# Kernel optimization log

Measured on AMD Instinct MI355X. Metric: run time of the kernel, lower is better.

The kernel has to match this reference:

```python
"""Hybrid autoregressive decoder trunk with DEPTH identical layers. Each layer computes
  h = h + RMSNorm_post_mix(Mixer(RMSNorm_pre_mix(h)))
  h = h + RMSNorm_post_ffn(ConvGLU(RMSNorm_pre_ffn(h)))
Mixer: one combined input projection whose columns are split among
  A) sliding-window (128) grouped-query softmax attention with learned per-head sinks and
     partial rotary (first quarter of each head dim, theta 500000), computed in banded 128-blocks;
  B) gated DeltaNet (delta rule with per-head exponential decay), short causal depthwise conv
     on q/k/v, L2-normalised q/k, gated per-head RMSNorm output, chunked form (chunk 64);
  plus two per-channel sigmoid gate vectors (one per branch). Each branch is projected to
  D_MODEL, gated, summed, then passed through one output projection.
ConvGLU: combined up-projection -> causal depthwise conv (width 3) -> SiLU(gate) * up -> down.
Inputs: x (BATCH, SEQ, D_MODEL) f32; positions (BATCH, SEQ) int32; per-layer weights stacked
on a leading DEPTH axis. Output: (BATCH, SEQ, D_MODEL).
"""
import numpy as np
import jax, jax.numpy as jnp
from jax import lax

D_MODEL = 2048
BATCH = 8
SEQ = 4096
DEPTH = 4

ATTN_HEADS = 16
ATTN_KV_HEADS = 4
ATTN_GROUP = ATTN_HEADS // ATTN_KV_HEADS
ATTN_HEAD_DIM = 128
WINDOW = 128
ATTN_BLOCK = 128
ROPE_THETA = 500000.0
ROT_DIM = ATTN_HEAD_DIM // 4
DN_HEADS = 16
DN_KEY_DIM = 128
DN_VALUE_DIM = 128
DN_CONV = 4
DN_CHUNK = 64
D_FF = 11 * D_MODEL // 4
FFN_CONV = 3
EPS = 1e-6

ATTN_Q_W = ATTN_HEADS * ATTN_HEAD_DIM
ATTN_KV_W = ATTN_KV_HEADS * ATTN_HEAD_DIM
DN_K_W = DN_HEADS * DN_KEY_DIM
DN_V_W = DN_HEADS * DN_VALUE_DIM
DN_QKV_W = 2 * DN_K_W + DN_V_W
IN_SPLITS = (ATTN_Q_W, ATTN_KV_W, ATTN_KV_W, DN_QKV_W, DN_HEADS, DN_HEADS, DN_V_W, D_MODEL, D_MODEL)
IN_WIDTH = sum(IN_SPLITS)


def rms_norm(x, w):
    xf = x.astype(jnp.float32)
    y = xf * lax.rsqrt(jnp.mean(xf * xf, axis=-1, keepdims=True) + EPS)
    return (y * w.astype(jnp.float32)).astype(x.dtype)


def l2_norm(x):
    return x * lax.rsqrt(jnp.sum(x * x, axis=-1, keepdims=True) + EPS)


def causal_depthwise_conv(x, w):
    k_width = w.shape[0]
    s = x.shape[1]
    xp = jnp.pad(x, ((0, 0), (k_width - 1, 0), (0, 0)))
    y = xp[:, 0:s] * w[0]
    for j in range(1, k_width):
        y = y + xp[:, j:j + s] * w[j]
    return y


def rope_tables(positions):
    inv_freq = ROPE_THETA ** (-jnp.arange(0, ROT_DIM, 2, dtype=jnp.float32) / ROT_DIM)
    ang = positions.astype(jnp.float32)[..., None] * inv_freq
    return jnp.cos(ang)[:, :, None, :], jnp.sin(ang)[:, :, None, :]


def partial_rope(x, cos, sin):
    half = ROT_DIM // 2
    x1 = x[..., :half].astype(jnp.float32)
    x2 = x[..., half:ROT_DIM].astype(jnp.float32)
    r1 = (x1 * cos - x2 * sin).astype(x.dtype)
    r2 = (x2 * cos + x1 * sin).astype(x.dtype)
    return jnp.concatenate([r1, r2, x[..., ROT_DIM:]], axis=-1)


def sliding_window_attention(q, k, v, sinks):
    b, s = q.shape[0], q.shape[1]
    nb = s // ATTN_BLOCK
    qb = q.reshape(b, nb, ATTN_BLOCK, ATTN_KV_HEADS, ATTN_GROUP, ATTN_HEAD_DIM).transpose(1, 0, 2, 3, 4, 5)

    def band(t):
        tb = t.reshape(b, nb, ATTN_BLOCK, ATTN_KV_HEADS, ATTN_HEAD_DIM)
        prev = jnp.concatenate([jnp.zeros_like(tb[:, :1]), tb[:, :-1]], axis=1)
        return jnp.concatenate([prev, tb], axis=2).transpose(1, 0, 2, 3, 4)

    kb, vb = band(k), band(v)
    r = jnp.arange(ATTN_BLOCK)[:, None]
    c = jnp.arange(2 * ATTN_BLOCK)[None, :]
    dist = r + ATTN_BLOCK - c
    in_band = (dist >= 0) & (dist < WINDOW)
    sink = sinks.astype(jnp.float32).reshape(ATTN_KV_HEADS, ATTN_GROUP)[None, :, :, None, None]
    scale = ATTN_HEAD_DIM ** -0.5

    def one_block(args):
        qi, ki, vi, bi = args
        logits = jnp.einsum('bqkgd,bckd->bkgqc', qi, ki).astype(jnp.float32) * scale
        valid = in_band & ((bi * ATTN_BLOCK - ATTN_BLOCK + c) >= 0)
        logits = jnp.where(valid, logits, -jnp.inf)
        m = jnp.maximum(jnp.max(logits, axis=-1, keepdims=True), sink)
        p = jnp.exp(logits - m)
        denom = jnp.sum(p, axis=-1, keepdims=True) + jnp.exp(sink - m)
        return jnp.einsum('bkgqc,bckd->bqkgd', (p / denom).astype(vi.dtype), vi)

    out = lax.map(one_block, (qb, kb, vb, jnp.arange(nb)))
    return out.transpose(1, 0, 2, 3, 4, 5).reshape(b, s, ATTN_Q_W)


def gated_delta_rule(q, k, v, beta, g):
    b, s, h, _ = q.shape
    nc = s // DN_CHUNK
    q = l2_norm(q) * (DN_KEY_DIM ** -0.5)
    k = l2_norm(k)

    def chunks(t):
        return t.reshape(b, nc, DN_CHUNK, h, t.shape[-1]).transpose(0, 1, 3, 2, 4)

    q, k, v = chunks(q), chunks(k), chunks(v)
    beta = beta.reshape(b, nc, DN_CHUNK, h).transpose(0, 1, 3, 2)
    g = jnp.cumsum(g.reshape(b, nc, DN_CHUNK, h).transpose(0, 1, 3, 2), axis=-1)
    tri = jnp.tril(jnp.ones((DN_CHUNK, DN_CHUNK), dtype=bool))
    strict = jnp.tril(jnp.ones((DN_CHUNK, DN_CHUNK), dtype=bool), -1)
    decay = jnp.exp(jnp.where(tri, g[..., :, None] - g[..., None, :], -jnp.inf))
    kk = jnp.einsum('bnhid,bnhjd->bnhij', k, k)
    a_mat = jnp.where(strict, beta[..., :, None] * kk * decay, 0.0)
    eye = jnp.eye(DN_CHUNK, dtype=jnp.float32)
    t_inv = lax.linalg.triangular_solve(eye + a_mat, jnp.broadcast_to(eye, a_mat.shape),
                                        left_side=True, lower=True, unit_diagonal=True)
    u = jnp.einsum('bnhij,bnhjd->bnhid', t_inv, v * beta[..., None])
    w = jnp.einsum('bnhij,bnhjd->bnhid', t_inv, k * (beta * jnp.exp(g))[..., None])
    qk = jnp.where(tri, jnp.einsum('bnhid,bnhjd->bnhij', q, k) * decay, 0.0)

    def step(state, inp):
        qc, kc, uc, wc, gc, qkc = inp
        v_new = uc - jnp.einsum('bhcd,bhde->bhce', wc, state)
        o = (jnp.einsum('bhcd,bhde->bhce', qc * jnp.exp(gc)[..., None], state)
             + jnp.einsum('bhij,bhje->bhie', qkc, v_new))
        g_last = gc[..., -1]
        state = (state * jnp.exp(g_last)[..., None, None]
                 + jnp.einsum('bhcd,bhce->bhde', kc * jnp.exp(g_last[..., None] - gc)[..., None], v_new))
        return state, o

    xs = tuple(jnp.moveaxis(t, 1, 0) for t in (q, k, u, w, g, qk))
    state0 = jnp.zeros((b, h, DN_KEY_DIM, DN_VALUE_DIM), jnp.float32)
    _, o = lax.scan(step, state0, xs)
    return o.transpose(1, 0, 3, 2, 4).reshape(b, s, h, DN_VALUE_DIM)


def hybrid_mixer(xn, cos, sin, w_in, sinks, dn_conv_w, dn_a_log, dn_dt_bias, dn_norm_w,
                 w_branch_attn, w_branch_dn, w_out):
    b, s, _ = xn.shape
    proj = xn @ w_in
    idx = np.cumsum(IN_SPLITS)[:-1].tolist()
    q_a, k_a, v_a, qkv_d, b_d, a_d, z_d, g_a, g_d = jnp.split(proj, idx, axis=-1)

    q_a = partial_rope(q_a.reshape(b, s, ATTN_HEADS, ATTN_HEAD_DIM), cos, sin)
    k_a = partial_rope(k_a.reshape(b, s, ATTN_KV_HEADS, ATTN_HEAD_DIM), cos, sin)
    v_a = v_a.reshape(b, s, ATTN_KV_HEADS, ATTN_HEAD_DIM)
    o_a = sliding_window_attention(q_a, k_a, v_a, sinks)

    qkv_d = jax.nn.silu(causal_depthwise_conv(qkv_d, dn_conv_w)).astype(jnp.float32)
    q_d, k_d, v_d = jnp.split(qkv_d, [DN_K_W, 2 * DN_K_W], axis=-1)
    beta = jax.nn.sigmoid(b_d.astype(jnp.float32))
    g = -jnp.exp(dn_a_log.astype(jnp.float32)) * jax.nn.softplus(b_d.dtype.type(1) * a_d.astype(jnp.float32) + dn_dt_bias.astype(jnp.float32))
    o_d = gated_delta_rule(q_d.reshape(b, s, DN_HEADS, DN_KEY_DIM), k_d.reshape(b, s, DN_HEADS, DN_KEY_DIM),
                           v_d.reshape(b, s, DN_HEADS, DN_VALUE_DIM), beta, g)
    z = z_d.reshape(b, s, DN_HEADS, DN_VALUE_DIM).astype(jnp.float32)
    o_d = (o_d * lax.rsqrt(jnp.mean(o_d * o_d, axis=-1, keepdims=True) + EPS)
           * dn_norm_w.astype(jnp.float32) * jax.nn.silu(z))
    o_d = o_d.reshape(b, s, DN_V_W).astype(xn.dtype)

    y = jax.nn.sigmoid(g_a) * (o_a @ w_branch_attn) + jax.nn.sigmoid(g_d) * (o_d @ w_branch_dn)
    return y @ w_out


def conv_glu_ffn(xn, w_up, conv_w, conv_b, w_down):
    u = causal_depthwise_conv(xn @ w_up, conv_w) + conv_b
    gate, val = jnp.split(u, 2, axis=-1)
    return (jax.nn.silu(gate) * val) @ w_down


def setup_inputs(seed: int = 0) -> dict:
    key = jax.random.key(seed)
    ks = jax.random.split(key, 20)
    f32 = jnp.float32
    L, D = DEPTH, D_MODEL

    def normal(k, shape, scale):
        return jax.random.normal(k, shape, f32) * scale

    def gain(k, shape):
        return 1.0 + 0.02 * jax.random.normal(k, shape, f32)

    x = normal(ks[0], (BATCH, SEQ, D), 1.0)
    positions = (jax.random.randint(ks[1], (BATCH, 1), 0, 4096, dtype=jnp.int32)
                 + jnp.arange(SEQ, dtype=jnp.int32)[None, :])
    dt = jnp.exp(jax.random.uniform(ks[7], (L, DN_HEADS), f32, np.log(1e-3), np.log(1e-1)))
    return {
        "x": x,
        "positions": positions,
        "norm_mix_pre": gain(ks[2], (L, D)),
        "w_in": normal(ks[3], (L, D, IN_WIDTH), D ** -0.5),
        "attn_sinks": normal(ks[4], (L, ATTN_HEADS), 1.0),
        "dn_conv_w": normal(ks[5], (L, DN_CONV, DN_QKV_W), DN_CONV ** -0.5),
        "dn_a_log": jnp.log(jax.random.uniform(ks[6], (L, DN_HEADS), f32, 1.0, 16.0)),
        "dn_dt_bias": dt + jnp.log(-jnp.expm1(-dt)),
        "dn_norm_w": gain(ks[8], (L, DN_VALUE_DIM)),
        "w_branch_attn": normal(ks[9], (L, ATTN_Q_W, D), ATTN_Q_W ** -0.5),
        "w_branch_dn": normal(ks[10], (L, DN_V_W, D), DN_V_W ** -0.5),
        "w_out": normal(ks[11], (L, D, D), D ** -0.5),
        "norm_mix_post": gain(ks[12], (L, D)),
        "norm_ffn_pre": gain(ks[13], (L, D)),
        "w_ffn_up": normal(ks[14], (L, D, 2 * D_FF), D ** -0.5),
        "ffn_conv_w": normal(ks[15], (L, FFN_CONV, 2 * D_FF), FFN_CONV ** -0.5),
        "ffn_conv_b": normal(ks[16], (L, 2 * D_FF), 0.01),
        "w_ffn_down": normal(ks[17], (L, D_FF, D), D_FF ** -0.5),
        "norm_ffn_post": gain(ks[18], (L, D)),
    }


def reference(x, positions, norm_mix_pre, w_in, attn_sinks, dn_conv_w, dn_a_log, dn_dt_bias, dn_norm_w,
              w_branch_attn, w_branch_dn, w_out, norm_mix_post, norm_ffn_pre, w_ffn_up, ffn_conv_w,
              ffn_conv_b, w_ffn_down, norm_ffn_post):
    cos, sin = rope_tables(positions)
    h = x
    for l in range(DEPTH):
        xn = rms_norm(h, norm_mix_pre[l])
        mix = hybrid_mixer(xn, cos, sin, w_in[l], attn_sinks[l], dn_conv_w[l], dn_a_log[l], dn_dt_bias[l],
                           dn_norm_w[l], w_branch_attn[l], w_branch_dn[l], w_out[l])
        h = h + rms_norm(mix, norm_mix_post[l])
        xf = rms_norm(h, norm_ffn_pre[l])
        f = conv_glu_ffn(xf, w_ffn_up[l], ffn_conv_w[l], ffn_conv_b[l], w_ffn_down[l])
        h = h + rms_norm(f, norm_ffn_post[l])
    return h
```

## Files before the change

kernel.hip:

```cpp
#include <hip/hip_runtime.h>
#include <cstdio>
#include <cstdint>

#ifndef MK_ONE_LAUNCH
#define MK_ONE_LAUNCH 1
#endif

typedef __bf16 bf16x2n_t __attribute__((ext_vector_type(2)));
typedef float f32x2n_t __attribute__((ext_vector_type(2)));
__device__ __forceinline__ unsigned pk2(float lo, float hi) { f32x2n_t v = {lo, hi}; return __builtin_bit_cast(unsigned, __builtin_convertvector(v, bf16x2n_t)); }
__device__ __forceinline__ float bf_lo(unsigned w) { return __uint_as_float(w << 16); }
__device__ __forceinline__ float bf_hi(unsigned w) { return __uint_as_float(w & 0xffff0000u); }
__device__ __forceinline__ float bf1(unsigned short h) { return __uint_as_float(((unsigned)h) << 16); }
__device__ __forceinline__ float sigmoidf_(float x) { return __builtin_amdgcn_rcpf(1.0f + __expf(-x)); }
__device__ __forceinline__ float siluf_(float x) { return x * __builtin_amdgcn_rcpf(1.0f + __expf(-x)); }

namespace pg8 {
#define PG8_LAS __attribute__((address_space(3)))
typedef unsigned short bf16_t;
typedef short bf16x8 __attribute__((ext_vector_type(8)));
typedef float f32x4 __attribute__((ext_vector_type(4)));
typedef unsigned u32x4 __attribute__((ext_vector_type(4)));
constexpr int BM = 256, BK = 64, HALF = 128, HTB = HALF * BK * 2  , STAGE_BYTES = 8 * HTB, NXCD = 8, WGM = 8;

__host__ __device__ __forceinline__ int lds_byte(int r, int c) { const int st = (r >> 4) * 2 + (c >> 5), rr = r & 15, cc = c & 31, ob = rr * 64 + cc * 2; return st * 1024 + (ob ^ (((ob >> 9) & 1) << 5)); }
__host__ __device__ __forceinline__ void stage_rc(int b, int& R, int& C) { const int st = b / 1024, sb = b % 1024, swz = sb ^ (((sb >> 9) & 1) << 5); R = (st >> 1) * 16 + swz / 64; C = (st & 1) * 32 + (swz % 64) / 2; }
__host__ __device__ __forceinline__ int perm32(int rho) { const int n = rho >> 4, i = rho & 15; return 8 * (i >> 2) + 4 * n + (i & 3); }

struct Unit { int pm, pn; };
struct Gemm { const bf16_t* A; const bf16_t* Bt; int M, N, K; };

struct StaticOrder {
    int nM, nN, nwg, G, c;
    __host__ __device__ void init(int M, int N, int G_, int c_) { nM = M / BM; nN = N / BM; nwg = nM * nN; G = G_; c = c_; }
    __host__ __device__ bool next(int i, Unit& u) const {
        const long L = (long)i * G + c; if (L >= nwg) return false;
        int wgid = (int)L; { const int q = nwg / NXCD, r = nwg % NXCD, xcd = wgid % NXCD, off = wgid / NXCD; wgid = (xcd < r ? xcd * (q + 1) : r * (q + 1) + (xcd - r) * q) + off; }
        const int nig = WGM * nN, gid = wgid / nig, fm = gid * WGM, gsz = (nM - fm) < WGM ? (nM - fm) : WGM;
        u.pm = fm + ((wgid % nig) % gsz); u.pn = (wgid % nig) / gsz; return true;
    }
    __device__ __forceinline__ void a_ready(const Unit&) const {}
    __device__ __forceinline__ void done(const Unit&) const {}
};

__device__ __forceinline__ u32x4 pack8v(const f32x4 v0, const f32x4 v1) { u32x4 w; w.x = pk2(v0[0], v0[1]); w.y = pk2(v0[2], v0[3]); w.z = pk2(v1[0], v1[1]); w.w = pk2(v1[2], v1[3]); return w; }
__device__ __forceinline__ void unpack8v(const u32x4 w, f32x4& v0, f32x4& v1) { v0[0] = bf_lo(w.x); v0[1] = bf_hi(w.x); v0[2] = bf_lo(w.y); v0[3] = bf_hi(w.y); v1[0] = bf_lo(w.z); v1[1] = bf_hi(w.z); v1[2] = bf_lo(w.w); v1[3] = bf_hi(w.w); }

struct EpiPlain {
    static constexpr bool PERM = true, AFTER_DRAIN = false;
    bf16_t* O; int ldc;
    __device__ __forceinline__ void operator()(const f32x4 (&acc)[2][2][4][2], const Unit& u, int wr, int wc, int fr, int fq) const {
        const int row0 = u.pm * BM + wr * 64 + fr, col0 = u.pn * BM + wc * 32 + 8 * fq;
#pragma unroll
        for (int ai = 0; ai < 2; ++ai)
#pragma unroll
            for (int m = 0; m < 4; ++m) { bf16_t* rowp = O + (size_t)(row0 + ai * HALF + m * 16) * ldc + col0;
#pragma unroll
                for (int bj = 0; bj < 2; ++bj) *(u32x4*)(rowp + bj * HALF) = pack8v(acc[ai][bj][m][0], acc[ai][bj][m][1]); }
    }
};

struct EpiInProj {
    static constexpr bool PERM = true, AFTER_DRAIN = false;
    bf16_t *QA, *KA, *VA, *QKVD, *ZD, *GA, *GD; float* BAf; const float* rope;
    __device__ __forceinline__ void operator()(const f32x4 (&acc)[2][2][4][2], const Unit& u, int wr, int wc, int fr, int fq) const {
        const int pn = u.pn; const int row0 = u.pm * BM + wr * 64 + fr;
        if (pn == 60) {
            if (wc == 0) {
#pragma unroll
                for (int ai = 0; ai < 2; ++ai)
#pragma unroll
                    for (int m = 0; m < 4; ++m) { float* p = BAf + (size_t)(row0 + ai * HALF + m * 16) * 32 + 8 * fq; *(f32x4*)p = acc[ai][0][m][0]; *(f32x4*)(p + 4) = acc[ai][0][m][1]; }
            }
            return;
        }
        bf16_t* base; int ldc, colt; bool rope_on = false;
        if (pn < 8) { base = QA; ldc = 2048; colt = pn * 256; rope_on = true; }
        else if (pn < 10) { base = KA; ldc = 512; colt = (pn - 8) * 256; rope_on = true; }
        else if (pn < 12) { base = VA; ldc = 512; colt = (pn - 10) * 256; }
        else if (pn < 36) { base = QKVD; ldc = 6144; colt = (pn - 12) * 256; }
        else if (pn < 44) { base = ZD; ldc = 2048; colt = (pn - 36) * 256; }
        else if (pn < 52) { base = GA; ldc = 2048; colt = (pn - 44) * 256; }
        else { base = GD; ldc = 2048; colt = (pn - 52) * 256; }
        const int col0 = colt + wc * 32 + 8 * fq;
        const bool do_rope = rope_on && (wc == 0);
        const float sg = (fq < 2) ? -1.f : 1.f;
#pragma unroll
        for (int ai = 0; ai < 2; ++ai)
#pragma unroll
            for (int m = 0; m < 4; ++m) { const int row = row0 + ai * HALF + m * 16; bf16_t* rowp = base + (size_t)row * ldc + col0;
                f32x4 c0 = {1.f, 1.f, 1.f, 1.f}, c1 = c0, s0 = {0.f, 0.f, 0.f, 0.f}, s1 = s0;
                if (do_rope) { const float* rp = rope + (size_t)row * 32 + 8 * (fq & 1); c0 = *(const f32x4*)rp; c1 = *(const f32x4*)(rp + 4); s0 = *(const f32x4*)(rp + 16); s1 = *(const f32x4*)(rp + 20); }
#pragma unroll
                for (int bj = 0; bj < 2; ++bj) { f32x4 v0 = acc[ai][bj][m][0], v1 = acc[ai][bj][m][1];
                    if (do_rope) { f32x4 p0, p1;
#pragma unroll
                        for (int e = 0; e < 4; ++e) { p0[e] = __shfl_xor(v0[e], 32); p1[e] = __shfl_xor(v1[e], 32); }
                        v0 = v0 * c0 + sg * (p0 * s0); v1 = v1 * c1 + sg * (p1 * s1); }
                    *(u32x4*)(rowp + bj * HALF) = pack8v(v0, v1); } }
    }
};

template <int MODE> struct EpiGate {
    static constexpr bool PERM = true, AFTER_DRAIN = false;
    bf16_t* Y; const bf16_t* G;
    __device__ __forceinline__ void operator()(const f32x4 (&acc)[2][2][4][2], const Unit& u, int wr, int wc, int fr, int fq) const {
        const int row0 = u.pm * BM + wr * 64 + fr, col0 = u.pn * BM + wc * 32 + 8 * fq;
#pragma unroll
        for (int ai = 0; ai < 2; ++ai)
#pragma unroll
            for (int m = 0; m < 4; ++m) { const size_t off = (size_t)(row0 + ai * HALF + m * 16) * 2048 + col0;
#pragma unroll
                for (int bj = 0; bj < 2; ++bj) { f32x4 g0, g1; unpack8v(*(const u32x4*)(G + off + bj * HALF), g0, g1);
                    f32x4 v0 = acc[ai][bj][m][0], v1 = acc[ai][bj][m][1];
#pragma unroll
                    for (int e = 0; e < 4; ++e) { v0[e] *= sigmoidf_(g0[e]); v1[e] *= sigmoidf_(g1[e]); }
                    if (MODE == 1) { f32x4 y0, y1; unpack8v(*(const u32x4*)(Y + off + bj * HALF), y0, y1); v0 += y0; v1 += y1; }
                    *(u32x4*)(Y + off + bj * HALF) = pack8v(v0, v1); } }
    }
};

template <class Epi, class Sched, bool ALIGN_EPI = false, bool SP2 = false>
__device__ __forceinline__ void gemm_phase(PG8_LAS unsigned char* lds, const Gemm g, const Sched& S, const Epi& E) {
    int tid_ = threadIdx.x; asm volatile("" : "+v"(tid_));
    const int tid = tid_, wid = __builtin_amdgcn_readfirstlane(tid >> 6), lane = tid & 63, wr = wid >> 2, wc = wid & 3, fr = lane & 15, fq = lane >> 4;
    const int K = g.K, nt = K / BK;
    unsigned voffA[2], voffB[2];
#pragma unroll
    for (int i = 0; i < 2; ++i) { int R, C; stage_rc(tid * 16 + i * 8192, R, C); const int Rb = Epi::PERM ? ((R & ~31) + perm32(R & 31)) : R;
        voffA[i] = (unsigned)(R * K + C) * 2u; voffB[i] = (unsigned)(Rb * K + C) * 2u; }
    const size_t kstep = (size_t)(BK * 2);
    const size_t hstep = (size_t)HALF * K * 2;
    const size_t tstep = 2 * hstep;
    const unsigned ldsw = (unsigned)wid * 1024u;
    const int aoff = lds_byte(wr * 64 + fr, fq * 8), boff = lds_byte(wc * 32 + fr, fq * 8);
#define PG8_SA(b, h) (((b) * 2 + (h)) * HTB)
#define PG8_SB(b, h) ((4 + (b) * 2 + (h)) * HTB)
#define PG8_STAGE(bufoff, gbase, voff) do { _Pragma("unroll") for (int _i = 0; _i < 2; ++_i) \
        __builtin_amdgcn_global_load_lds((const unsigned*)((const char*)(gbase) + (voff)[_i]), (PG8_LAS unsigned*)(lds + (bufoff) + ldsw + _i * 8192), 16, 0, 0); } while (0)
#define PG8_LDA(dst, b, h) do { _Pragma("unroll") for (int m = 0; m < 4; ++m) _Pragma("unroll") for (int k = 0; k < 2; ++k) dst[m][k] = *(const PG8_LAS bf16x8*)(lds + PG8_SA(b, h) + aoff + m * 2048 + k * 1024); } while (0)
#define PG8_LDB(dst, b, h) do { _Pragma("unroll") for (int n = 0; n < 2; ++n) _Pragma("unroll") for (int k = 0; k < 2; ++k) dst[n][k] = *(const PG8_LAS bf16x8*)(lds + PG8_SB(b, h) + boff + n * 2048 + k * 1024); } while (0)
#define PG8_MMA(ai, bj, At, Bt) do { __builtin_amdgcn_s_setprio(1); _Pragma("unroll") for (int m = 0; m < 4; ++m) _Pragma("unroll") for (int n = 0; n < 2; ++n) _Pragma("unroll") for (int k = 0; k < 2; ++k) \
        acc[ai][bj][m][n] = __builtin_amdgcn_mfma_f32_16x16x32_bf16(Bt[n][k], At[m][k], acc[ai][bj][m][n], 0, 0, 0); __builtin_amdgcn_s_setprio(0); } while (0)
#define PG8_WAIT_V(n) asm volatile("s_waitcnt vmcnt(" #n ")" ::: "memory")
#define PG8_WAIT_L(n) asm volatile("s_waitcnt lgkmcnt(" #n ")" ::: "memory")
#define PG8_BAR __builtin_amdgcn_s_barrier()
#define PG8_SCHED __builtin_amdgcn_sched_barrier(0)
    Unit cur, nxt; int ui = 0;
    if (!S.next(0, cur)) return;
    f32x4 acc[2][2][4][2];
#pragma unroll
    for (int a = 0; a < 2; ++a)
#pragma unroll
        for (int b = 0; b < 2; ++b)
#pragma unroll
            for (int m = 0; m < 4; ++m)
#pragma unroll
                for (int n = 0; n < 2; ++n) acc[a][b][m][n] = (f32x4){0.f, 0.f, 0.f, 0.f};
    bf16x8 At[4][2], B0[2][2], B1[2][2];
    const char* cA = (const char*)g.A + (size_t)cur.pm * tstep; const char* cB = (const char*)g.Bt + (size_t)cur.pn * tstep;
    S.a_ready(cur);
    if constexpr (SP2) {
        PG8_STAGE(PG8_SB(0, 0), cB, voffB); PG8_STAGE(PG8_SB(0, 1), cB + hstep, voffB); PG8_STAGE(PG8_SA(0, 0), cA, voffA); PG8_STAGE(PG8_SA(0, 1), cA + hstep, voffA);
        if (wr == 1) PG8_BAR;
        PG8_WAIT_V(2); PG8_BAR;
        PG8_STAGE(PG8_SB(1, 0), cB + kstep, voffB); PG8_STAGE(PG8_SA(1, 0), cA + kstep, voffA); PG8_STAGE(PG8_SB(1, 1), cB + hstep + kstep, voffB);
        PG8_WAIT_V(6); PG8_BAR;
    } else {
        PG8_STAGE(PG8_SB(0, 0), cB, voffB); PG8_STAGE(PG8_SA(0, 0), cA, voffA); PG8_STAGE(PG8_SB(0, 1), cB + hstep, voffB); PG8_STAGE(PG8_SA(0, 1), cA + hstep, voffA);
        if (wr == 1) PG8_BAR;
        PG8_WAIT_V(4); PG8_BAR;
        PG8_STAGE(PG8_SB(1, 0), cB + kstep, voffB); PG8_STAGE(PG8_SA(1, 0), cA + kstep, voffA); PG8_STAGE(PG8_SB(1, 1), cB + hstep + kstep, voffB);
        PG8_WAIT_V(6); PG8_BAR;
    }
    for (;;) {
        const bool has_next = S.next(ui + 1, nxt);
        const char* nA = has_next ? (const char*)g.A + (size_t)nxt.pm * tstep : cA; const char* nB = has_next ? (const char*)g.Bt + (size_t)nxt.pn * tstep : cB;
        for (int t = 0; t < nt; t += 2) {
            const bool last = (t == nt - 2);
            const char* a1 = cA + (size_t)(t + 1) * kstep;
            const char* a2 = last ? nA : cA + (size_t)(t + 2) * kstep; const char* b2 = last ? nB : cB + (size_t)(t + 2) * kstep;
            const char* a3 = a2 + kstep; const char* b3 = b2 + kstep;
            if (last && has_next) S.a_ready(nxt);
            if constexpr (SP2) {
            PG8_LDB(B0, 0, 0); PG8_LDB(B1, 0, 1); PG8_SCHED; PG8_LDA(At, 0, 0); PG8_STAGE(PG8_SA(1, 1), a1 + hstep, voffA);
            PG8_WAIT_V(8); PG8_WAIT_L(0); PG8_BAR; PG8_MMA(0, 0, At, B0); PG8_MMA(0, 1, At, B1); PG8_BAR; PG8_SCHED;
            PG8_LDA(At, 0, 1); PG8_STAGE(PG8_SB(0, 0), b2, voffB); PG8_STAGE(PG8_SB(0, 1), b2 + hstep, voffB); PG8_STAGE(PG8_SA(0, 0), a2, voffA);
            PG8_WAIT_V(8); PG8_WAIT_L(0); PG8_BAR; PG8_MMA(1, 0, At, B0); PG8_MMA(1, 1, At, B1); PG8_BAR; PG8_SCHED;
            PG8_LDB(B0, 1, 0); PG8_LDB(B1, 1, 1); PG8_SCHED; PG8_LDA(At, 1, 0); PG8_STAGE(PG8_SA(0, 1), a2 + hstep, voffA);
            PG8_WAIT_V(8); PG8_WAIT_L(0); PG8_BAR; PG8_MMA(0, 0, At, B0); PG8_MMA(0, 1, At, B1); PG8_BAR; PG8_SCHED;
            PG8_LDA(At, 1, 1); PG8_STAGE(PG8_SB(1, 0), b3, voffB); PG8_STAGE(PG8_SB(1, 1), b3 + hstep, voffB); PG8_STAGE(PG8_SA(1, 0), a3, voffA);
            PG8_WAIT_V(8); PG8_WAIT_L(0); PG8_BAR; PG8_MMA(1, 0, At, B0); PG8_MMA(1, 1, At, B1); PG8_BAR; PG8_SCHED;
            } else {
            PG8_LDB(B0, 0, 0); PG8_SCHED; PG8_LDA(At, 0, 0); PG8_STAGE(PG8_SA(1, 1), a1 + hstep, voffA);
            PG8_WAIT_L(8); PG8_BAR; PG8_WAIT_L(0); PG8_MMA(0, 0, At, B0); PG8_BAR; PG8_SCHED;
            PG8_LDB(B1, 0, 1); PG8_STAGE(PG8_SB(0, 0), b2, voffB);
            PG8_BAR; PG8_WAIT_L(0); PG8_MMA(0, 1, At, B1); PG8_BAR;
            PG8_LDA(At, 0, 1); PG8_STAGE(PG8_SA(0, 0), a2, voffA);
            PG8_BAR; PG8_WAIT_L(0); PG8_MMA(1, 0, At, B0); PG8_BAR; PG8_SCHED;
            PG8_STAGE(PG8_SB(0, 1), b2 + hstep, voffB);
            PG8_WAIT_V(6); PG8_BAR; PG8_MMA(1, 1, At, B1); PG8_BAR;
            PG8_LDB(B0, 1, 0); PG8_SCHED; PG8_LDA(At, 1, 0); PG8_STAGE(PG8_SA(0, 1), a2 + hstep, voffA);
            PG8_WAIT_L(8); PG8_BAR; PG8_WAIT_L(0); PG8_MMA(0, 0, At, B0); PG8_BAR; PG8_SCHED;
            PG8_LDB(B1, 1, 1); PG8_STAGE(PG8_SB(1, 0), b3, voffB);
            PG8_BAR; PG8_WAIT_L(0); PG8_MMA(0, 1, At, B1); PG8_BAR;
            PG8_LDA(At, 1, 1); PG8_STAGE(PG8_SA(1, 0), a3, voffA);
            PG8_BAR; PG8_WAIT_L(0); PG8_MMA(1, 0, At, B0); PG8_BAR; PG8_SCHED;
            PG8_STAGE(PG8_SB(1, 1), b3 + hstep, voffB);
            PG8_WAIT_V(6); PG8_BAR; PG8_MMA(1, 1, At, B1); PG8_BAR;
            }
        }
        if constexpr (ALIGN_EPI) { if (wr == 0) PG8_BAR; }
        if constexpr (!Epi::AFTER_DRAIN) { E(acc, cur, wr, wc, fr, fq); S.done(cur); }
        if (!has_next) break;
#pragma unroll
        for (int a = 0; a < 2; ++a)
#pragma unroll
            for (int b = 0; b < 2; ++b)
#pragma unroll
                for (int m = 0; m < 4; ++m)
#pragma unroll
                    for (int n = 0; n < 2; ++n) acc[a][b][m][n] = (f32x4){0.f, 0.f, 0.f, 0.f};
        cur = nxt; cA = nA; cB = nB; ++ui;
        if constexpr (ALIGN_EPI) { if (wr == 1) PG8_BAR; }
    }
    PG8_WAIT_V(0);
    if constexpr (!ALIGN_EPI) { if (wr == 0) PG8_BAR; }
    PG8_BAR;
    if constexpr (Epi::AFTER_DRAIN) { E.fused(acc, cur, wr, wc, fr, fq, lds, wid, lane); S.done(cur); }
#undef PG8_SA
#undef PG8_SB
#undef PG8_STAGE
#undef PG8_LDA
#undef PG8_LDB
#undef PG8_MMA
#undef PG8_WAIT_V
#undef PG8_WAIT_L
#undef PG8_BAR
#undef PG8_SCHED
}
}

#define LAS __attribute__((address_space(3)))
typedef unsigned short bf16_t;
typedef float f32x4 __attribute__((ext_vector_type(4)));
typedef unsigned u32x4 __attribute__((ext_vector_type(4)));
typedef unsigned u32x2 __attribute__((ext_vector_type(2)));
constexpr int NB = 8, SEQ = 4096, T = NB * SEQ, D = 2048, DEPTH = 4;
constexpr int NIN_ORIG = 15392, NIN = 15616, DFF = 5632, NUP = 2 * DFF;
constexpr int NWAVES = 8, NTHREADS = 512;
constexpr float EPS = 1e-6f;
constexpr int NPH = 12;
constexpr int NPHASES = DEPTH * NPH;

constexpr size_t MiB = 1ull << 20;
constexpr size_t WS_CTL = 0, CTL_ZERO_BYTES = 1 * MiB;
constexpr size_t WS_ROPE = 1 * MiB;
constexpr size_t WS_BA = 5 * MiB;
constexpr size_t WT_IN = 16 * MiB, WT_BA = 77 * MiB, WT_BD = 85 * MiB, WT_OUT = 93 * MiB, WT_UP = 101 * MiB, WT_DOWN = 145 * MiB;
constexpr size_t WS_XN = 168 * MiB;
constexpr size_t WS_QA = 296 * MiB;
constexpr size_t WS_KA = 424 * MiB, WS_VA = 456 * MiB;
constexpr size_t WS_QKVD = 488 * MiB;
constexpr size_t WS_ZD = 872 * MiB;
constexpr size_t WS_GA = 1000 * MiB, WS_GD = 1128 * MiB;
constexpr size_t WS_DN = 1256 * MiB;
constexpr size_t WS_END = 1834 * MiB;
constexpr int CW_BAR = 4096;
constexpr int CW_QUEUE = 16384;

constexpr int LDS_BYTES = 163840;
constexpr int MISC_OFF = 163840 - 256;

#define VM_WAIT() asm volatile("s_waitcnt vmcnt(0)" ::: "memory")
#define LDS_BARRIER() do { asm volatile("s_waitcnt lgkmcnt(0)" ::: "memory"); __builtin_amdgcn_s_barrier(); asm volatile("" ::: "memory"); } while (0)

#define XB_TMO      128
#define XB_XCNT(j)  (256  + 64 * (j))
#define XB_XSUB(j)  (1280 + 64 * (j))
#define XB_XGEN(j)  (2304 + 64 * (j))
#define XB_TOP      3328
#define XB_TOPGEN   3392
#define XCD_BAR_WORDS 3456
#define XB_SPIN_CAP (1u << 22)

__device__ __forceinline__ unsigned xb_ld(unsigned* p)              { return __hip_atomic_load(p, __ATOMIC_RELAXED, __HIP_MEMORY_SCOPE_AGENT); }
__device__ __forceinline__ unsigned xb_add(unsigned* p, unsigned v) { return __hip_atomic_fetch_add(p, v, __ATOMIC_RELAXED, __HIP_MEMORY_SCOPE_AGENT); }
__device__ __forceinline__ unsigned xb_xcc_id() { return (unsigned)__builtin_amdgcn_s_getreg((3 << 11) | 20) & 0xFu; }
#define XB_SPIN(cond, bar) do { unsigned _sp = 0; while (cond) { __builtin_amdgcn_s_sleep(1); \
    if ((++_sp & 255u) == 0u) { if (xb_ld(&(bar)[XB_TMO])) break; if (_sp > XB_SPIN_CAP) { atomicAdd(&(bar)[XB_TMO], 1u); break; } } } } while (0)

struct XcdBarrier {
    unsigned* bar; unsigned x;
    volatile LAS unsigned* st;
};
__device__ __forceinline__ XcdBarrier xcd_barrier_post(unsigned* bar, volatile LAS unsigned* st) {
    XcdBarrier b; b.bar = bar; b.x = xb_xcc_id(); b.st = st;
    if (threadIdx.x == 0) (void)xb_add(&bar[XB_XCNT(b.x)], 1u);
    return b;
}
__device__ __forceinline__ void xcd_barrier_complete(unsigned* bar, unsigned x, unsigned& nloc, unsigned& nx) {
    const unsigned G = gridDim.x * gridDim.y * gridDim.z;
    unsigned sum, cnt, mine, sp = 0u;
    for (;;) {
        sum = 0u; cnt = 0u; mine = 0u;
#pragma unroll
        for (unsigned j = 0; j < 16; ++j) { const unsigned c = xb_ld(&bar[XB_XCNT(j)]); sum += c; cnt += (c > 0u) ? 1u : 0u; mine = (j == x) ? c : mine; }
        if (sum == G) break;
        __builtin_amdgcn_s_sleep(1);
        if ((++sp & 255u) == 0u) { if (xb_ld(&bar[XB_TMO])) break; if (sp > XB_SPIN_CAP) { atomicAdd(&bar[XB_TMO], 1u); break; } }
    }
    nloc = mine > 0u ? mine : 1u; nx = cnt > 0u ? cnt : 1u;
}
__device__ __forceinline__ void xcd_barrier(const XcdBarrier& b) {
    asm volatile("s_waitcnt vmcnt(0)" ::: "memory");
    __syncthreads();
    if (threadIdx.x == 0) {
        unsigned* bar = b.bar;
        __builtin_amdgcn_s_waitcnt(0);
        unsigned nloc = b.st[0], nx = b.st[1];
        if (nloc == 0u) { xcd_barrier_complete(bar, b.x, nloc, nx); b.st[0] = nloc; b.st[1] = nx; }
        const unsigned old = xb_add(&bar[XB_XSUB(b.x)], 1u);
        const unsigned gen = old / nloc;
        if (old + 1u == (gen + 1u) * nloc) {
            __builtin_amdgcn_fence(__ATOMIC_RELEASE, "agent");
            asm volatile("s_waitcnt vmcnt(0)" ::: "memory");
            const unsigned og = xb_add(&bar[XB_TOP], 1u);
            const unsigned tg = og / nx;
            if (og + 1u == (tg + 1u) * nx) xb_add(&bar[XB_TOPGEN], 1u);
            else XB_SPIN(xb_ld(&bar[XB_TOPGEN]) == tg, bar);
            __builtin_amdgcn_fence(__ATOMIC_ACQUIRE, "agent");
            xb_add(&bar[XB_XGEN(b.x)], 1u);
            asm volatile("s_waitcnt vmcnt(0)" ::: "memory");
        } else {
            XB_SPIN(xb_ld(&bar[XB_XGEN(b.x)]) == gen, bar);
            __builtin_amdgcn_fence(__ATOMIC_ACQUIRE, "agent");
            asm volatile("s_waitcnt vmcnt(0)" ::: "memory");
        }
    }
    __syncthreads();
}

struct Args { const void* in[19]; float* out; unsigned char* ws; int ph_lo, ph_hi; };
struct Frame {
    LAS unsigned char* lds;
    int tid, lane, wave;
    unsigned char* ws;
    const float* x; const int* pos; float* out;
};

__device__ __forceinline__ float wave_sum(float v) {
#pragma unroll
    for (int o = 1; o < 64; o <<= 1) v += __shfl_xor(v, o);
    return v;
}
__device__ __forceinline__ float wave_max(float v) {
#pragma unroll
    for (int o = 1; o < 64; o <<= 1) v = fmaxf(v, __shfl_xor(v, o));
    return v;
}

__device__ __forceinline__ void transpose_item(const float* W, int K, int N, bf16_t* WT, LAS float* scr, int item, int lane, bool remap) {
    const int nblk = N / 32, kb = item / nblk, nb = item % nblk, k0 = 64 * kb, n0 = 32 * nb;
    int n0d = n0;
    if (remap) n0d = (n0 < 9216) ? n0 : ((n0 == 9216) ? 15360 : n0 - 32);
#pragma unroll 8
    for (int i = 0; i < 32; ++i) { const int kk = 2 * i + (lane >> 5); scr[kk * 33 + (lane & 31)] = W[(size_t)(k0 + kk) * N + n0 + (lane & 31)]; }
    asm volatile("s_waitcnt lgkmcnt(0)" ::: "memory");
    const int c = lane & 7;
#pragma unroll
    for (int j = 0; j < 4; ++j) { const int n = (lane >> 3) + 8 * j; const LAS float* s = scr + (8 * c) * 33 + n;
        u32x4 o; o.x = pk2(s[0 * 33], s[1 * 33]); o.y = pk2(s[2 * 33], s[3 * 33]); o.z = pk2(s[4 * 33], s[5 * 33]); o.w = pk2(s[6 * 33], s[7 * 33]);
        *(u32x4*)(WT + (size_t)(n0d + n) * K + k0 + 8 * c) = o; }
    asm volatile("s_waitcnt lgkmcnt(0)" ::: "memory");
}
__device__ __forceinline__ void ph_convert_weights(Frame& F, const __attribute__((address_space(4))) Args* a, int l) {
    LAS float* scr = (LAS float*)(F.lds + F.wave * 8448);
    const int gw = blockIdx.x * NWAVES + F.wave, NGW = gridDim.x * NWAVES;
    constexpr int I_IN = (D / 64) * (NIN_ORIG / 32), I_SQ = (D / 64) * (D / 32), I_UP = (D / 64) * (NUP / 32), I_DN = (DFF / 64) * (D / 32);
    constexpr int NITEMS = I_IN + 3 * I_SQ + I_UP + I_DN;
    const float* w_in = (const float*)a->in[3] + (size_t)l * D * NIN_ORIG;
    const float* w_ba = (const float*)a->in[9] + (size_t)l * D * D;
    const float* w_bd = (const float*)a->in[10] + (size_t)l * D * D;
    const float* w_out = (const float*)a->in[11] + (size_t)l * D * D;
    const float* w_up = (const float*)a->in[14] + (size_t)l * D * NUP;
    const float* w_dn = (const float*)a->in[17] + (size_t)l * DFF * D;
    for (int it = gw; it < NITEMS; it += NGW) {
        int r = it;
        if (r < I_IN) { transpose_item(w_in, D, NIN_ORIG, (bf16_t*)(F.ws + WT_IN), scr, r, F.lane, true); continue; } r -= I_IN;
        if (r < I_SQ) { transpose_item(w_ba, D, D, (bf16_t*)(F.ws + WT_BA), scr, r, F.lane, false); continue; } r -= I_SQ;
        if (r < I_SQ) { transpose_item(w_bd, D, D, (bf16_t*)(F.ws + WT_BD), scr, r, F.lane, false); continue; } r -= I_SQ;
        if (r < I_SQ) { transpose_item(w_out, D, D, (bf16_t*)(F.ws + WT_OUT), scr, r, F.lane, false); continue; } r -= I_SQ;
        if (r < I_UP) { transpose_item(w_up, D, NUP, (bf16_t*)(F.ws + WT_UP), scr, r, F.lane, false); continue; } r -= I_UP;
        transpose_item(w_dn, DFF, D, (bf16_t*)(F.ws + WT_DOWN), scr, r, F.lane, false);
    }
    { u32x4* z = (u32x4*)(F.ws + WT_IN + (size_t)NIN_ORIG * D * 2); const int n16 = (NIN - NIN_ORIG) * D * 2 / 16;
      for (int i = blockIdx.x * NTHREADS + F.tid; i < n16; i += gridDim.x * NTHREADS) z[i] = (u32x4){0u, 0u, 0u, 0u}; }
}

__device__ const float INV_FREQ[16] = {1.000000000e+00f, 4.403665960e-01f, 1.939227432e-01f, 8.539710194e-02f, 3.760603070e-02f, 1.656043902e-02f, 7.292664610e-03f, 3.211445874e-03f,
                                       1.414213562e-03f, 6.227723788e-04f, 2.742481884e-04f, 1.207697351e-04f, 5.318296098e-05f, 2.341999971e-05f, 1.031338616e-05f, 4.541670478e-06f};
__device__ __forceinline__ void ph_rope_table(Frame& F) {
    float* rope = (float*)(F.ws + WS_ROPE);
    for (int idx = blockIdx.x * NTHREADS + F.tid; idx < T * 16; idx += gridDim.x * NTHREADS) {
        const int t = idx >> 4, i = idx & 15;
        const float angf = (float)F.pos[t] * INV_FREQ[i];
        const double ang = (double)angf;
        const double TWO_PI = 6.283185307179586476925;
        const double r = ang - rint(ang / TWO_PI) * TWO_PI;
        const double r2 = r * r;
        double c = 1.0, s = r, tc = 1.0, ts = r;
#pragma unroll
        for (int k = 1; k <= 14; ++k) { tc *= -r2 / (double)((2 * k - 1) * (2 * k)); c += tc; ts *= -r2 / (double)((2 * k) * (2 * k + 1)); s += ts; }
        rope[(size_t)t * 32 + i] = (float)c; rope[(size_t)t * 32 + 16 + i] = (float)s;
    }
}

__device__ __forceinline__ void ph_norm_first(Frame& F, const float* x, const float* w, bf16_t* xn) {
    const int gw = blockIdx.x * NWAVES + F.wave, NGW = gridDim.x * NWAVES;
    for (int row = gw; row < T; row += NGW) {
        const float* xr = x + (size_t)row * D + 8 * F.lane;
        f32x4 v[4][2]; float ss = 0.f;
#pragma unroll
        for (int j = 0; j < 4; ++j) { v[j][0] = *(const f32x4*)(xr + 512 * j); v[j][1] = *(const f32x4*)(xr + 512 * j + 4);
#pragma unroll
            for (int e = 0; e < 4; ++e) ss += v[j][0][e] * v[j][0][e] + v[j][1][e] * v[j][1][e]; }
        const float rstd = 1.0f / sqrtf(wave_sum(ss) * (1.0f / D) + EPS);
#pragma unroll
        for (int j = 0; j < 4; ++j) { const f32x4 w0 = *(const f32x4*)(w + 512 * j + 8 * F.lane), w1 = *(const f32x4*)(w + 512 * j + 8 * F.lane + 4);
            const f32x4 a0 = v[j][0] * rstd * w0, a1 = v[j][1] * rstd * w1;
            u32x4 o; o.x = pk2(a0[0], a0[1]); o.y = pk2(a0[2], a0[3]); o.z = pk2(a1[0], a1[1]); o.w = pk2(a1[2], a1[3]);
            *(u32x4*)(xn + (size_t)row * D + 512 * j + 8 * F.lane) = o; }
    }
}
__device__ __forceinline__ void ph_norm_res(Frame& F, const bf16_t* src, const float* w1, const float* base, float* out, const float* w2, bf16_t* xn) {
    const int gw = blockIdx.x * NWAVES + F.wave, NGW = gridDim.x * NWAVES;
    for (int row = gw; row < T; row += NGW) {
        const size_t ro = (size_t)row * D + 8 * F.lane;
        f32x4 v[4][2]; float ss = 0.f;
#pragma unroll
        for (int j = 0; j < 4; ++j) { const u32x4 s = *(const u32x4*)(src + ro + 512 * j);
            v[j][0][0] = bf_lo(s.x); v[j][0][1] = bf_hi(s.x); v[j][0][2] = bf_lo(s.y); v[j][0][3] = bf_hi(s.y);
            v[j][1][0] = bf_lo(s.z); v[j][1][1] = bf_hi(s.z); v[j][1][2] = bf_lo(s.w); v[j][1][3] = bf_hi(s.w);
#pragma unroll
            for (int e = 0; e < 4; ++e) ss += v[j][0][e] * v[j][0][e] + v[j][1][e] * v[j][1][e]; }
        const float rstd = 1.0f / sqrtf(wave_sum(ss) * (1.0f / D) + EPS);
        float ss2 = 0.f;
#pragma unroll
        for (int j = 0; j < 4; ++j) { const f32x4 w0 = *(const f32x4*)(w1 + 512 * j + 8 * F.lane), w1v = *(const f32x4*)(w1 + 512 * j + 8 * F.lane + 4);
            const f32x4 b0 = *(const f32x4*)(base + ro + 512 * j), b1 = *(const f32x4*)(base + ro + 512 * j + 4);
            v[j][0] = b0 + v[j][0] * rstd * w0; v[j][1] = b1 + v[j][1] * rstd * w1v;
            *(f32x4*)(out + ro + 512 * j) = v[j][0]; *(f32x4*)(out + ro + 512 * j + 4) = v[j][1];
#pragma unroll
            for (int e = 0; e < 4; ++e) ss2 += v[j][0][e] * v[j][0][e] + v[j][1][e] * v[j][1][e]; }
        if (w2) {
            const float rstd2 = 1.0f / sqrtf(wave_sum(ss2) * (1.0f / D) + EPS);
#pragma unroll
            for (int j = 0; j < 4; ++j) { const f32x4 w0 = *(const f32x4*)(w2 + 512 * j + 8 * F.lane), w1v = *(const f32x4*)(w2 + 512 * j + 8 * F.lane + 4);
                const f32x4 a0 = v[j][0] * rstd2 * w0, a1 = v[j][1] * rstd2 * w1v;
                u32x4 o; o.x = pk2(a0[0], a0[1]); o.y = pk2(a0[2], a0[3]); o.z = pk2(a1[0], a1[1]); o.w = pk2(a1[2], a1[3]);
                *(u32x4*)(xn + ro + 512 * j) = o; }
        }
    }
}

__device__ __forceinline__ void ph_ffn_act(Frame& F, const bf16_t* U, const float* cw, const float* cb, bf16_t* ACT) {
    constexpr int NCI = DFF / 512;
    const int cg = F.tid & 63, rs = F.tid >> 6;
    for (int it = blockIdx.x; it < (T / 64) * NCI; it += gridDim.x) {
        const int ri = it / NCI, ci = it % NCI;
        const int r0 = ri * 64 + rs * 8, ch = ci * 512 + cg * 8;
        const int tl = r0 & (SEQ - 1);
        float wg[3][8], wv[3][8], bg[8], bv[8];
#pragma unroll
        for (int j = 0; j < 3; ++j) { const f32x4 a0 = *(const f32x4*)(cw + (size_t)j * NUP + ch), a1 = *(const f32x4*)(cw + (size_t)j * NUP + ch + 4), c0 = *(const f32x4*)(cw + (size_t)j * NUP + DFF + ch), c1 = *(const f32x4*)(cw + (size_t)j * NUP + DFF + ch + 4);
#pragma unroll
            for (int e = 0; e < 4; ++e) { wg[j][e] = a0[e]; wg[j][4 + e] = a1[e]; wv[j][e] = c0[e]; wv[j][4 + e] = c1[e]; } }
        { const f32x4 a0 = *(const f32x4*)(cb + ch), a1 = *(const f32x4*)(cb + ch + 4), c0 = *(const f32x4*)(cb + DFF + ch), c1 = *(const f32x4*)(cb + DFF + ch + 4);
#pragma unroll
          for (int e = 0; e < 4; ++e) { bg[e] = a0[e]; bg[4 + e] = a1[e]; bv[e] = c0[e]; bv[4 + e] = c1[e]; } }
        float g0[8], g1[8], v0[8], v1[8];
#pragma unroll
        for (int e = 0; e < 8; ++e) { g0[e] = g1[e] = v0[e] = v1[e] = 0.f; }
        if (tl >= 2) { u32x4 a = *(const u32x4*)(U + (size_t)(r0 - 2) * NUP + ch), b = *(const u32x4*)(U + (size_t)(r0 - 2) * NUP + DFF + ch);
            g0[0] = bf_lo(a.x); g0[1] = bf_hi(a.x); g0[2] = bf_lo(a.y); g0[3] = bf_hi(a.y); g0[4] = bf_lo(a.z); g0[5] = bf_hi(a.z); g0[6] = bf_lo(a.w); g0[7] = bf_hi(a.w);
            v0[0] = bf_lo(b.x); v0[1] = bf_hi(b.x); v0[2] = bf_lo(b.y); v0[3] = bf_hi(b.y); v0[4] = bf_lo(b.z); v0[5] = bf_hi(b.z); v0[6] = bf_lo(b.w); v0[7] = bf_hi(b.w); }
        if (tl >= 1) { u32x4 a = *(const u32x4*)(U + (size_t)(r0 - 1) * NUP + ch), b = *(const u32x4*)(U + (size_t)(r0 - 1) * NUP + DFF + ch);
            g1[0] = bf_lo(a.x); g1[1] = bf_hi(a.x); g1[2] = bf_lo(a.y); g1[3] = bf_hi(a.y); g1[4] = bf_lo(a.z); g1[5] = bf_hi(a.z); g1[6] = bf_lo(a.w); g1[7] = bf_hi(a.w);
            v1[0] = bf_lo(b.x); v1[1] = bf_hi(b.x); v1[2] = bf_lo(b.y); v1[3] = bf_hi(b.y); v1[4] = bf_lo(b.z); v1[5] = bf_hi(b.z); v1[6] = bf_lo(b.w); v1[7] = bf_hi(b.w); }
#pragma unroll
        for (int r = 0; r < 8; ++r) {
            const u32x4 a = *(const u32x4*)(U + (size_t)(r0 + r) * NUP + ch), b = *(const u32x4*)(U + (size_t)(r0 + r) * NUP + DFF + ch);
            float g2[8], v2[8], o[8];
            g2[0] = bf_lo(a.x); g2[1] = bf_hi(a.x); g2[2] = bf_lo(a.y); g2[3] = bf_hi(a.y); g2[4] = bf_lo(a.z); g2[5] = bf_hi(a.z); g2[6] = bf_lo(a.w); g2[7] = bf_hi(a.w);
            v2[0] = bf_lo(b.x); v2[1] = bf_hi(b.x); v2[2] = bf_lo(b.y); v2[3] = bf_hi(b.y); v2[4] = bf_lo(b.z); v2[5] = bf_hi(b.z); v2[6] = bf_lo(b.w); v2[7] = bf_hi(b.w);
#pragma unroll
            for (int e = 0; e < 8; ++e) { const float g = wg[0][e] * g0[e] + wg[1][e] * g1[e] + wg[2][e] * g2[e] + bg[e]; const float v = wv[0][e] * v0[e] + wv[1][e] * v1[e] + wv[2][e] * v2[e] + bv[e];
                o[e] = siluf_(g) * v; g0[e] = g1[e]; g1[e] = g2[e]; v0[e] = v1[e]; v1[e] = v2[e]; }
            u32x4 w; w.x = pk2(o[0], o[1]); w.y = pk2(o[2], o[3]); w.z = pk2(o[4], o[5]); w.w = pk2(o[6], o[7]);
            *(u32x4*)(ACT + (size_t)(r0 + r) * DFF + ch) = w;
        }
    }
}

__device__ __forceinline__ void ph_attn_naive(Frame& F, bf16_t* QA, const bf16_t* KA, const bf16_t* VA, const float* sinks) {
    const int gw = blockIdx.x * NWAVES + F.wave, NGW = gridDim.x * NWAVES;
    const int lane = F.lane;
    for (int it = gw; it < T * 16; it += NGW) {
        const int row = it >> 4, hd = it & 15, kvh = hd >> 2, tl = row & (SEQ - 1);
        const float sink = sinks[hd];
        float s[2];
#pragma unroll
        for (int half = 0; half < 2; ++half) {
            const int off = 127 - (half * 64 + lane);
            float acc = 0.f;
            if (off <= tl) {
                const bf16_t* kp = KA + (size_t)(row - off) * 512 + kvh * 128; const bf16_t* qp = QA + (size_t)row * 2048 + hd * 128;
#pragma unroll 4
                for (int c = 0; c < 16; ++c) { const u32x4 kk = *(const u32x4*)(kp + 8 * c), qq = *(const u32x4*)(qp + 8 * c);
                    acc += bf_lo(kk.x) * bf_lo(qq.x) + bf_hi(kk.x) * bf_hi(qq.x) + bf_lo(kk.y) * bf_lo(qq.y) + bf_hi(kk.y) * bf_hi(qq.y)
                         + bf_lo(kk.z) * bf_lo(qq.z) + bf_hi(kk.z) * bf_hi(qq.z) + bf_lo(kk.w) * bf_lo(qq.w) + bf_hi(kk.w) * bf_hi(qq.w); }
                s[half] = acc * 0.08838834764831845f;
            } else s[half] = -__builtin_inff();
        }
        const float m = fmaxf(wave_max(fmaxf(s[0], s[1])), sink);
        const float p0 = __expf(s[0] - m), p1 = __expf(s[1] - m);
        const float denom = wave_sum(p0 + p1) + __expf(sink - m);
        float o0 = 0.f, o1 = 0.f;
        for (int j = 0; j < 128; ++j) {
            const float pj = __shfl((j < 64) ? p0 : p1, j & 63);
            const int off = 127 - j;
            if (off <= tl) { const unsigned vv = *(const unsigned*)(VA + (size_t)(row - off) * 512 + kvh * 128 + 2 * lane); o0 += pj * bf_lo(vv); o1 += pj * bf_hi(vv); }
        }
        const float inv = 1.0f / denom;
        asm volatile("" ::: "memory");
        *(unsigned*)(QA + (size_t)row * 2048 + hd * 128 + 2 * lane) = pk2(o0 * inv, o1 * inv);
    }
}

typedef short bf16x8_t __attribute__((ext_vector_type(8)));
typedef short s16x4_t __attribute__((ext_vector_type(4)));
typedef float f32x16_t __attribute__((ext_vector_type(16)));
#define MFMA32(a, b, c) __builtin_amdgcn_mfma_f32_32x32x16_bf16((a), (b), (c), 0, 0, 0)
__device__ __forceinline__ s16x4_t lds_tr16(LAS unsigned char* p) { typedef short v4i16_t __attribute__((ext_vector_type(4))); return __builtin_bit_cast(s16x4_t, __builtin_amdgcn_ds_read_tr16_b64_v4i16((LAS v4i16_t*)p)); }
__device__ __forceinline__ void ph_attn(Frame& F, const bf16_t* QA, bf16_t* OA, const bf16_t* KA, const bf16_t* VA, const float* sinks, int first, int stride) {
    LAS unsigned char* Ks = F.lds; LAS unsigned char* Vs = F.lds + 65536;
    const int lane = F.lane, w = F.wave, r = lane & 31, h = lane >> 5;
    const int vlane = ((4 * h + ((lane & 15) >> 2)) * 256) + (16 * ((lane >> 4) & 1) + 4 * (lane & 3)) * 2;
    for (int it = first; it < NB * 32 * 4; it += stride) {
        const int kvh = it & 3, blk = (it >> 2) & 31, b = it >> 7;
        const int t0 = b * SEQ + blk * 128;
        const int tk0 = (blk > 0) ? t0 - 128 : t0;
#pragma unroll
        for (int j = 0; j < 8; ++j) { const int cid = F.tid + 512 * j, key = cid >> 4, c16 = cid & 15;
            const int tok = (key < 128) ? tk0 + key : t0 + key - 128;
            const u32x4 kv = *(const u32x4*)(KA + (size_t)tok * 512 + kvh * 128 + c16 * 8), vv = *(const u32x4*)(VA + (size_t)tok * 512 + kvh * 128 + c16 * 8);
            *(LAS u32x4*)(Ks + key * 256 + ((c16 ^ (key & 15)) << 4)) = kv; *(LAS u32x4*)(Vs + key * 256 + c16 * 16) = vv; }
        LDS_BARRIER();
        const int hd = kvh * 4 + (w >> 1);
        const float sink = sinks[hd];
#pragma unroll 1
        for (int si = 0; si < 2; ++si) {
            const int s = 2 * (w & 1) + si;
            const bf16_t* qrow = QA + (size_t)(t0 + 32 * s + r) * 2048 + hd * 128; bf16_t* orow = OA + (size_t)(t0 + 32 * s + r) * 2048 + hd * 128;
            bf16x8_t qf[8];
#pragma unroll
            for (int ks = 0; ks < 8; ++ks) qf[ks] = *(const bf16x8_t*)(qrow + 16 * ks + 8 * h);
            f32x16_t S[5];
#pragma unroll
            for (int ct = 0; ct < 5; ++ct) { f32x16_t acc;
#pragma unroll
                for (int i = 0; i < 16; ++i) acc[i] = 0.f;
                const int key = 32 * (s + ct) + r;
#pragma unroll
                for (int ks = 0; ks < 8; ++ks) { const bf16x8_t kf = *(const LAS bf16x8_t*)(Ks + key * 256 + (((2 * ks + h) ^ (key & 15)) << 4)); acc = MFMA32(kf, qf[ks], acc); }
                S[ct] = acc; }
            const int qi = 32 * s + r;
            float mx = -__builtin_inff();
#pragma unroll
            for (int ct = 0; ct < 5; ++ct)
#pragma unroll
                for (int i = 0; i < 16; ++i) { const int c = 32 * (s + ct) + (i & 3) + 8 * (i >> 2) + 4 * h;
                    const bool valid = (c > qi) && (c <= qi + 128) && (blk > 0 || c >= 128);
                    const float v = valid ? S[ct][i] * 0.08838834764831845f : -__builtin_inff(); S[ct][i] = v; mx = fmaxf(mx, v); }
            mx = fmaxf(mx, __shfl_xor(mx, 32));
            const float m = fmaxf(mx, sink);
            float sum = 0.f;
#pragma unroll
            for (int ct = 0; ct < 5; ++ct)
#pragma unroll
                for (int i = 0; i < 16; ++i) { const float p = __expf(S[ct][i] - m); S[ct][i] = p; sum += p; }
            sum += __shfl_xor(sum, 32);
            const float inv = 1.0f / (sum + __expf(sink - m));
            f32x16_t O[4];
#pragma unroll
            for (int dt = 0; dt < 4; ++dt)
#pragma unroll
                for (int i = 0; i < 16; ++i) O[dt][i] = 0.f;
#pragma unroll
            for (int ct = 0; ct < 5; ++ct)
#pragma unroll
                for (int s2 = 0; s2 < 2; ++s2) {
                    u32x4 pw; pw.x = pk2(S[ct][8 * s2 + 0], S[ct][8 * s2 + 1]); pw.y = pk2(S[ct][8 * s2 + 2], S[ct][8 * s2 + 3]); pw.z = pk2(S[ct][8 * s2 + 4], S[ct][8 * s2 + 5]); pw.w = pk2(S[ct][8 * s2 + 6], S[ct][8 * s2 + 7]);
                    const bf16x8_t pf = __builtin_bit_cast(bf16x8_t, pw);
                    LAS unsigned char* vb = Vs + vlane + (32 * (s + ct) + 16 * s2) * 256;
#pragma unroll
                    for (int dt = 0; dt < 4; ++dt) { const s16x4_t va = lds_tr16(vb + dt * 64), vc = lds_tr16(vb + dt * 64 + 2048);
                        const bf16x8_t vf = __builtin_shufflevector(va, vc, 0, 1, 2, 3, 4, 5, 6, 7);
                        O[dt] = MFMA32(vf, pf, O[dt]); }
                }
#pragma unroll
            for (int dt = 0; dt < 4; ++dt)
#pragma unroll
                for (int gq = 0; gq < 4; ++gq) { u32x2 o; o.x = pk2(O[dt][4 * gq] * inv, O[dt][4 * gq + 1] * inv); o.y = pk2(O[dt][4 * gq + 2] * inv, O[dt][4 * gq + 3] * inv);
                    *(u32x2*)(orow + 32 * dt + 8 * gq + 4 * h) = o; }
        }
        LDS_BARRIER();
    }
}

#ifndef DUP_S1
#define DUP_S1 1
#endif
#ifndef DUP_S2
#define DUP_S2 1
#endif
#ifndef DUP_S3
#define DUP_S3 1
#endif
#ifndef DUP_S5
#define DUP_S5 1
#endif
#ifndef DUP_SOLVE
#define DUP_SOLVE 0
#endif
constexpr int DR_W = 0, DR_QG = 16384, DR_KG = 32768, DR_QK = 49152, DR_DL = 57344, DR_U = 57600, DR_BYTES = 73984;
constexpr int DN_LBUF = 58368;
#define MFMA16(a, b, c) __builtin_amdgcn_mfma_f32_16x16x32_bf16((a), (b), (c), 0, 0, 0)
__device__ __forceinline__ int tsw(int row, int col) { return row * 272 + col * 2; }
__device__ __forceinline__ bf16_t bf16r(float v) { return (bf16_t)(pk2(v, 0.f) & 0xffffu); }
__device__ __forceinline__ void unpack8(const u32x4 w, float* o) { o[0] = bf_lo(w.x); o[1] = bf_hi(w.x); o[2] = bf_lo(w.y); o[3] = bf_hi(w.y); o[4] = bf_lo(w.z); o[5] = bf_hi(w.z); o[6] = bf_lo(w.w); o[7] = bf_hi(w.w); }
__device__ __forceinline__ bf16x8_t packstep(const f32x16_t& X, const int s) { u32x4 p; p.x = pk2(X[8 * s], X[8 * s + 1]); p.y = pk2(X[8 * s + 2], X[8 * s + 3]); p.z = pk2(X[8 * s + 4], X[8 * s + 5]); p.w = pk2(X[8 * s + 6], X[8 * s + 7]); return __builtin_bit_cast(bf16x8_t, p); }

__device__ __forceinline__ bf16x8_t mk_b(const f32x4 p, const f32x4 q) { u32x4 w; w.x = pk2(p[0], p[1]); w.y = pk2(p[2], p[3]); w.z = pk2(q[0], q[1]); w.w = pk2(q[2], q[3]); return __builtin_bit_cast(bf16x8_t, w); }
__device__ __forceinline__ bf16x8_t mk_a(const u32x2 p, const u32x2 q) { u32x4 w; w.x = p.x; w.y = p.y; w.z = q.x; w.w = q.y; return __builtin_bit_cast(bf16x8_t, w); }
__device__ __forceinline__ void ph_dn_prep(Frame& F, const bf16_t* QKVD, const float* BAf, const float* convw, const float* a_log, const float* dt_bias, unsigned char* DN) {
    const int hb = F.tid >> 8, lw = (F.tid >> 6) & 3, lane = F.lane;
    int ltid = F.tid & 255;
#define DN_LAUNDER() asm volatile("" : "+v"(ltid))
    LAS unsigned char* HB = F.lds + hb * 75776;
    LAS unsigned char* QH = HB; LAS unsigned char* KH = HB + 17408; LAS unsigned char* VH = HB + 34816;
    LAS float* AD = (LAS float*)(HB + 52224);
    LAS unsigned char* ABF = HB + 56320;
    LAS unsigned char* QKS = HB + 64512;
    LAS unsigned char* TIB = HB + 72704;
    LAS float* SC = (LAS float*)(HB + 74752);
    u32x4 xr[3][7];
#define DN_LOADRAW(IT) do { const int hp_ = (IT) & 7, cidx_ = (IT) >> 3, h_ = 2 * hp_ + hb, n_ = cidx_ & 63; const int cg_ = ltid & 15, rs_ = ltid >> 4; \
        _Pragma("unroll") for (int sec_ = 0; sec_ < 3; ++sec_) { const int col_ = sec_ * 2048 + h_ * 128 + 8 * cg_; \
            _Pragma("unroll") for (int k_ = 0; k_ < 7; ++k_) { const int rloc_ = 4 * rs_ - 3 + k_; \
                if (n_ * 64 + rloc_ >= 0) xr[sec_][k_] = *(const u32x4*)(QKVD + (size_t)(cidx_ * 64 + rloc_) * 6144 + col_); else xr[sec_][k_] = (u32x4){0u, 0u, 0u, 0u}; } } } while (0)
    for (int it = blockIdx.x; it < NB * 64 * 8; it += gridDim.x) {
        const int hp = it & 7, cidx = it >> 3, h = 2 * hp + hb, b = cidx >> 6, n = cidx & 63;
        const int tb = cidx * 64;
        unsigned char* rec = DN + (size_t)((b * 16 + h) * 64 + n) * DR_BYTES;
        DN_LAUNDER();
        DN_LOADRAW(it);
        { const int cg = ltid & 15, rs = ltid >> 4;
#pragma unroll
          for (int sec = 0; sec < 3; ++sec) {
              const int col = sec * 2048 + h * 128 + 8 * cg;
              float wv[4][8];
#pragma unroll
              for (int j = 0; j < 4; ++j) { const f32x4 a0 = *(const f32x4*)(convw + j * 6144 + col), a1 = *(const f32x4*)(convw + j * 6144 + col + 4);
#pragma unroll
                  for (int e = 0; e < 4; ++e) { wv[j][e] = a0[e]; wv[j][4 + e] = a1[e]; } }
              LAS unsigned char* tile = (sec == 0) ? QH : ((sec == 1) ? KH : VH);
#pragma unroll
              for (int rr = 0; rr < 4; ++rr) { float o[8]; float ss = 0.f; float x0[8], x1[8], x2[8], x3[8]; unpack8(xr[sec][rr], x0); unpack8(xr[sec][rr + 1], x1); unpack8(xr[sec][rr + 2], x2); unpack8(xr[sec][rr + 3], x3);
#pragma unroll
                  for (int e = 0; e < 8; ++e) { const float a = wv[0][e] * x0[e] + wv[1][e] * x1[e] + wv[2][e] * x2[e] + wv[3][e] * x3[e]; o[e] = siluf_(a); ss += o[e] * o[e]; }
                  if (sec < 2) { ss += __shfl_xor(ss, 1); ss += __shfl_xor(ss, 2); ss += __shfl_xor(ss, 4); ss += __shfl_xor(ss, 8);
                      const float sc = __builtin_amdgcn_rsqf(ss + 1e-6f) * ((sec == 0) ? 0.08838834764831845f : 1.0f);
#pragma unroll
                      for (int e = 0; e < 8; ++e) o[e] *= sc; }
                  u32x4 pw; pw.x = pk2(o[0], o[1]); pw.y = pk2(o[2], o[3]); pw.z = pk2(o[4], o[5]); pw.w = pk2(o[6], o[7]);
                  *(LAS u32x4*)(tile + tsw(4 * rs + rr, 8 * cg)) = pw; }
              __builtin_amdgcn_sched_barrier(0);
          } }
        if (lw == 0) { const int i = lane; const size_t tok = (size_t)tb + i;
            const float bd = BAf[tok * 32 + h], ad = BAf[tok * 32 + 16 + h];
            const float xs = ad + dt_bias[h]; const float sp = (xs > 20.f) ? xs : log1pf(__expf(xs));
            float gc = -__expf(a_log[h]) * sp;
            int ln = lane; asm volatile("" : "+v"(ln));
#pragma unroll
            for (int o = 1; o < 64; o <<= 1) { const int src = (ln >= o) ? ln - o : ln; const float t = __builtin_bit_cast(float, __builtin_amdgcn_ds_bpermute(src << 2, __builtin_bit_cast(int, gc))); if (ln >= o) gc += t; }
            const float gl = __builtin_bit_cast(float, __builtin_amdgcn_readlane(__builtin_bit_cast(int, gc), 63));
            SC[i] = sigmoidf_(bd); SC[64 + i] = gc; SC[128 + i] = __expf(gc); SC[192 + i] = __expf(gl - gc);
            if (lane == 0) *(float*)(rec + DR_DL) = __expf(gl); }
        LDS_BARRIER();
        { const int I = lw, fr = lane & 15, fq = lane >> 4;
          bf16x8_t ak[4], aq[4];
#pragma unroll
          for (int ks = 0; ks < 4; ++ks) { ak[ks] = *(const LAS bf16x8_t*)(KH + tsw(16 * I + fr, 32 * ks + 8 * fq)); aq[ks] = *(const LAS bf16x8_t*)(QH + tsw(16 * I + fr, 32 * ks + 8 * fq)); }
          float gci[4], bti[4];
#pragma unroll
          for (int q = 0; q < 4; ++q) { gci[q] = SC[64 + 16 * I + 4 * fq + q]; bti[q] = SC[16 * I + 4 * fq + q]; }
#pragma unroll
          for (int J = 0; J < 4; ++J) { f32x4 ckk = {0.f, 0.f, 0.f, 0.f}, cqk = ckk;
#pragma unroll
              for (int ks = 0; ks < 4; ++ks) { const bf16x8_t bfr = *(const LAS bf16x8_t*)(KH + tsw(16 * J + fr, 32 * ks + 8 * fq)); ckk = MFMA16(ak[ks], bfr, ckk); cqk = MFMA16(aq[ks], bfr, cqk); }
              const int j = 16 * J + fr; const float gcj = SC[64 + j];
#pragma unroll
              for (int q = 0; q < 4; ++q) { const int i = 16 * I + 4 * fq + q; const float ex = __expf(fminf(gci[q] - gcj, 0.f));
                  const float av = (j < i) ? bti[q] * ckk[q] * ex : 0.f;
                  *(LAS bf16_t*)(ABF + (i * 64 + j) * 2) = bf16r(-av);
                  if (J == I) AD[I * 256 + (4 * fq + q) * 16 + fr] = av;
                  *(LAS bf16_t*)(QKS + (i * 64 + j) * 2) = bf16r((j <= i) ? cqk[q] * ex : 0.f); } } }
        LDS_BARRIER();
        DN_LAUNDER();
#pragma unroll
        for (int q4 = 0; q4 < 4; ++q4) { const int p = ltid + 256 * q4, mk = p >> 6, lp = p & 63, hh = lp >> 5, rr = lp & 31, mt = mk >> 3, ks = mk & 7, row = 32 * mt + rr;
            const u32x2 a = *(const LAS u32x2*)(QH + tsw(row, 16 * ks + 4 * hh)), b2 = *(const LAS u32x2*)(QH + tsw(row, 16 * ks + 8 + 4 * hh));
            const float sc = SC[128 + row];
            u32x4 o; o.x = pk2(bf_lo(a.x) * sc, bf_hi(a.x) * sc); o.y = pk2(bf_lo(a.y) * sc, bf_hi(a.y) * sc); o.z = pk2(bf_lo(b2.x) * sc, bf_hi(b2.x) * sc); o.w = pk2(bf_lo(b2.y) * sc, bf_hi(b2.y) * sc);
            *(u32x4*)(rec + DR_QG + p * 16) = o; }
#pragma unroll
        for (int q4 = 0; q4 < 4; ++q4) { const int p = ltid + 256 * q4, mk = p >> 6, lp = p & 63, hh = lp >> 5, rr = lp & 31, mt = mk >> 2, ks = mk & 3, d = 32 * mt + rr;
            float v[8];
#pragma unroll
            for (int j = 0; j < 8; ++j) { const int cc = 16 * ks + 8 * (j >> 2) + 4 * hh + (j & 3); v[j] = bf1(*(const LAS bf16_t*)(KH + tsw(cc, d))) * SC[192 + cc]; }
            u32x4 o; o.x = pk2(v[0], v[1]); o.y = pk2(v[2], v[3]); o.z = pk2(v[4], v[5]); o.w = pk2(v[6], v[7]);
            *(u32x4*)(rec + DR_KG + p * 16) = o; }
#pragma unroll
        for (int q2 = 0; q2 < 2; ++q2) { const int p = ltid + 256 * q2, mk = p >> 6, lp = p & 63, hh = lp >> 5, rr = lp & 31, mt = mk >> 2, ks = mk & 3, i = 32 * mt + rr;
            const u32x2 a = *(const LAS u32x2*)(QKS + (i * 64 + 16 * ks + 4 * hh) * 2), b2 = *(const LAS u32x2*)(QKS + (i * 64 + 16 * ks + 8 + 4 * hh) * 2);
            u32x4 o; o.x = a.x; o.y = a.y; o.z = b2.x; o.w = b2.y;
            *(u32x4*)(rec + DR_QK + p * 16) = o; }
        if (lw == 0) { const int I = lane >> 4, cc = lane & 15; const LAS float* ad = AD + I * 256;
            float t[16];
#pragma unroll
            for (int i = 0; i < 16; ++i) { float s = 0.f;
#pragma unroll
                for (int j = 0; j < i; ++j) s += ad[i * 16 + j] * t[j];
                t[i] = ((i == cc) ? 1.f : 0.f) - s; }
#pragma unroll
            for (int m = 0; m < 16; ++m) *(LAS bf16_t*)(TIB + ((I * 16 + m) * 16 + cc) * 2) = bf16r(t[m]); }
        LDS_BARRIER();
        DN_LAUNDER();
        { const int fr = lane & 15, fq = lane >> 4;
          const u32x2 z2 = {0u, 0u}; const f32x4 z4 = {0.f, 0.f, 0.f, 0.f};
          bf16x8_t aT[4], a10, a2x, a3x, a32;
#pragma unroll
          for (int I = 0; I < 4; ++I) aT[I] = mk_a(*(const LAS u32x2*)(TIB + ((I * 16 + fr) * 16 + 4 * fq) * 2), z2);
          a10 = mk_a(*(const LAS u32x2*)(ABF + ((16 + fr) * 64 + 4 * fq) * 2), z2);
          a2x = mk_a(*(const LAS u32x2*)(ABF + ((32 + fr) * 64 + 4 * fq) * 2), *(const LAS u32x2*)(ABF + ((32 + fr) * 64 + 16 + 4 * fq) * 2));
          a3x = mk_a(*(const LAS u32x2*)(ABF + ((48 + fr) * 64 + 4 * fq) * 2), *(const LAS u32x2*)(ABF + ((48 + fr) * 64 + 16 + 4 * fq) * 2));
          a32 = mk_a(*(const LAS u32x2*)(ABF + ((48 + fr) * 64 + 32 + 4 * fq) * 2), z2);
          float bt[4][4], eg[4][4];
#pragma unroll
          for (int I = 0; I < 4; ++I)
#pragma unroll
              for (int q = 0; q < 4; ++q) { bt[I][q] = SC[16 * I + 4 * fq + q]; eg[I][q] = SC[128 + 16 * I + 4 * fq + q]; }
#pragma unroll 1
          for (int pass = 0; pass < 2; ++pass) {
#pragma unroll
              for (int tt = 0; tt < 2; ++tt) { const int col = 16 * (2 * lw + tt) + fr;
                  f32x4 R[4];
#pragma unroll
                  for (int I = 0; I < 4; ++I)
#pragma unroll
                      for (int q = 0; q < 4; ++q) { const int row = 16 * I + 4 * fq + q;
                          R[I][q] = (pass == 0) ? -bf1(*(const LAS bf16_t*)(KH + tsw(row, col))) * bt[I][q] * eg[I][q] : bf1(*(const LAS bf16_t*)(VH + tsw(row, col))) * bt[I][q]; }
                  const f32x4 X0 = MFMA16(aT[0], mk_b(R[0], z4), z4);
                  const f32x4 E1 = MFMA16(a10, mk_b(X0, z4), R[1]);
                  const f32x4 X1 = MFMA16(aT[1], mk_b(E1, z4), z4);
                  const f32x4 E2 = MFMA16(a2x, mk_b(X0, X1), R[2]);
                  const f32x4 X2 = MFMA16(aT[2], mk_b(E2, z4), z4);
                  f32x4 E3 = MFMA16(a3x, mk_b(X0, X1), R[3]);
                  E3 = MFMA16(a32, mk_b(X2, z4), E3);
                  const f32x4 X3 = MFMA16(aT[3], mk_b(E3, z4), z4);
                  if (pass == 0) {
#pragma unroll
                      for (int q = 0; q < 4; ++q) { *(LAS bf16_t*)(QH + tsw(4 * fq + q, col)) = bf16r(X0[q]); *(LAS bf16_t*)(QH + tsw(16 + 4 * fq + q, col)) = bf16r(X1[q]);
                          *(LAS bf16_t*)(QH + tsw(32 + 4 * fq + q, col)) = bf16r(X2[q]); *(LAS bf16_t*)(QH + tsw(48 + 4 * fq + q, col)) = bf16r(X3[q]); }
                  } else {
                      u32x2 o; o.x = pk2(X0[0], X0[1]); o.y = pk2(X0[2], X0[3]); *(LAS u32x2*)(KH + col * 128 + (4 * fq) * 2) = o;
                      o.x = pk2(X1[0], X1[1]); o.y = pk2(X1[2], X1[3]); *(LAS u32x2*)(KH + col * 128 + (16 + 4 * fq) * 2) = o;
                      o.x = pk2(X2[0], X2[1]); o.y = pk2(X2[2], X2[3]); *(LAS u32x2*)(KH + col * 128 + (32 + 4 * fq) * 2) = o;
                      o.x = pk2(X3[0], X3[1]); o.y = pk2(X3[2], X3[3]); *(LAS u32x2*)(KH + col * 128 + (48 + 4 * fq) * 2) = o; }
              }
              if (pass == 0) LDS_BARRIER();
          } }
        LDS_BARRIER();
        DN_LAUNDER();
#pragma unroll
        for (int q4 = 0; q4 < 4; ++q4) { const int p = ltid + 256 * q4, mk = p >> 6, lp = p & 63, hh = lp >> 5, rr = lp & 31, mt = mk >> 3, ks = mk & 7, row = 32 * mt + rr;
            const u32x2 a = *(const LAS u32x2*)(QH + tsw(row, 16 * ks + 4 * hh)), b2 = *(const LAS u32x2*)(QH + tsw(row, 16 * ks + 8 + 4 * hh));
            u32x4 o; o.x = a.x; o.y = a.y; o.z = b2.x; o.w = b2.y;
            *(u32x4*)(rec + DR_W + p * 16) = o; }
#pragma unroll
        for (int q2 = 0; q2 < 2; ++q2) { const int p = ltid + 256 * q2, mk = p >> 6, lp = p & 63, hh = lp >> 5, rr = lp & 31, ct = mk >> 2, et = mk & 3, e = 32 * et + rr;
            u32x2 g[4];
#pragma unroll
            for (int gq = 0; gq < 4; ++gq) g[gq] = *(const LAS u32x2*)(KH + e * 128 + (32 * ct + 8 * gq + 4 * hh) * 2);
            u32x4 o0, o1; o0.x = g[0].x; o0.y = g[0].y; o0.z = g[1].x; o0.w = g[1].y; o1.x = g[2].x; o1.y = g[2].y; o1.z = g[3].x; o1.w = g[3].y;
            *(u32x4*)(rec + DR_U + p * 32) = o0; *(u32x4*)(rec + DR_U + p * 32 + 16) = o1; }
        LDS_BARRIER();
    }
#undef DN_LAUNDER
#undef DN_LOADRAW
}

__device__ __forceinline__ void dn_epilogue(Frame& F, LAS unsigned char* Ob  , const u32x4 (&zr)[4], const f32x4 (&nw)[8], bf16_t* OD, int tok0, int h) {
    const int t2 = F.tid - 256, c = t2 >> 2, cq = t2 & 3;
    float ov[32]; float ss = 0.f;
#pragma unroll
    for (int k = 0; k < 4; ++k) { unpack8(*(const LAS u32x4*)(Ob + (c * 128 + 32 * cq + 8 * k) * 2), ov + 8 * k);
#pragma unroll
        for (int e = 0; e < 8; ++e) ss += ov[8 * k + e] * ov[8 * k + e]; }
    ss += __shfl_xor(ss, 1); ss += __shfl_xor(ss, 2);
    const float rstd = __builtin_amdgcn_rsqf(ss * (1.0f / 128.f) + EPS);
    bf16_t* op = OD + (size_t)(tok0 + c) * 2048 + h * 128 + 32 * cq;
#pragma unroll
    for (int k2 = 0; k2 < 4; ++k2) { float z[8]; unpack8(zr[k2], z);
        float y[8];
#pragma unroll
        for (int e = 0; e < 4; ++e) { y[e] = ov[8 * k2 + e] * rstd * nw[2 * k2][e] * siluf_(z[e]); y[4 + e] = ov[8 * k2 + 4 + e] * rstd * nw[2 * k2 + 1][e] * siluf_(z[4 + e]); }
        u32x4 o; o.x = pk2(y[0], y[1]); o.y = pk2(y[2], y[3]); o.z = pk2(y[4], y[5]); o.w = pk2(y[6], y[7]);
        *(u32x4*)(op + 8 * k2) = o; }
}
__device__ __forceinline__ void ph_dn_scan(Frame& F, int it, const bf16_t* ZD, bf16_t* OD, const float* norm_w, const unsigned char* DN) {
    const int b = it >> 4, h = it & 15, lane = F.lane, w = F.wave;
    const unsigned char* recs = DN + (size_t)((b * 16 + h) * 64) * DR_BYTES;
    const __amdgpu_buffer_rsrc_t rsrc = __builtin_amdgcn_make_buffer_rsrc((void*)recs, 0, 64 * DR_BYTES, 0x00020000);
#define BLD16(voff, soff) __builtin_bit_cast(u32x4, __builtin_amdgcn_raw_buffer_load_b128(rsrc, (voff), (soff), 0))
    LAS unsigned char* Ob = F.lds + 2 * DN_LBUF;
    if (w < 4) {
        f32x16_t S[4];
#pragma unroll
        for (int dt = 0; dt < 4; ++dt)
#pragma unroll
            for (int i = 0; i < 16; ++i) S[dt][i] = 0.f;
        u32x4 ucur[2][2];
#pragma unroll
        for (int ct = 0; ct < 2; ++ct) { ucur[ct][0] = BLD16(lane * 32, DR_U + (ct * 4 + w) * 2048); ucur[ct][1] = BLD16(lane * 32 + 16, DR_U + (ct * 4 + w) * 2048); }
        LDS_BARRIER();
#pragma unroll 1
        for (int n = 0; n < 64; ++n) {
            LAS unsigned char* buf = F.lds + (n & 1) * DN_LBUF;
            const float dl = *(const LAS float*)(buf + DR_DL);
            f32x16_t v[2], o[2];
#pragma unroll
            for (int ct = 0; ct < 2; ++ct) { float t0[8], t1[8]; unpack8(ucur[ct][0], t0); unpack8(ucur[ct][1], t1);
#pragma unroll
                for (int i = 0; i < 8; ++i) { v[ct][i] = t0[i]; v[ct][8 + i] = t1[i]; o[ct][i] = 0.f; o[ct][8 + i] = 0.f; } }
            if (n + 1 < 64) {
#pragma unroll
                for (int ct = 0; ct < 2; ++ct) { ucur[ct][0] = BLD16(lane * 32, (n + 1) * DR_BYTES + DR_U + (ct * 4 + w) * 2048); ucur[ct][1] = BLD16(lane * 32 + 16, (n + 1) * DR_BYTES + DR_U + (ct * 4 + w) * 2048); } }
            bf16x8_t fa[3][4], fb[2][6];
#define SC_LDA(ks) do { _Pragma("unroll") for (int ct_ = 0; ct_ < 2; ++ct_) { fa[(ks) % 3][2 * ct_] = *(const LAS bf16x8_t*)(buf + DR_W + ((ct_ * 8 + (ks)) * 64 + lane) * 16); fa[(ks) % 3][2 * ct_ + 1] = *(const LAS bf16x8_t*)(buf + DR_QG + ((ct_ * 8 + (ks)) * 64 + lane) * 16); } } while (0)
#define SC_LDB(k2) do { if ((k2) < 2) fb[(k2) & 1][0] = *(const LAS bf16x8_t*)(buf + DR_QK + ((0 * 4 + (k2)) * 64 + lane) * 16); fb[(k2) & 1][1] = *(const LAS bf16x8_t*)(buf + DR_QK + ((1 * 4 + (k2)) * 64 + lane) * 16); \
                _Pragma("unroll") for (int dt_ = 0; dt_ < 4; ++dt_) fb[(k2) & 1][2 + dt_] = *(const LAS bf16x8_t*)(buf + DR_KG + ((dt_ * 4 + (k2)) * 64 + lane) * 16); } while (0)
            SC_LDA(0); SC_LDA(1);
#pragma unroll
            for (int ks = 0; ks < 8; ++ks) {
                if (ks + 2 < 8) SC_LDA(ks + 2); else if (ks == 7) SC_LDB(0);
                __builtin_amdgcn_sched_barrier(0);
                const bf16x8_t sp = packstep(S[ks >> 1], ks & 1);
#pragma unroll
                for (int ct = 0; ct < 2; ++ct) { v[ct] = MFMA32(fa[ks % 3][2 * ct], sp, v[ct]); o[ct] = MFMA32(fa[ks % 3][2 * ct + 1], sp, o[ct]); }
                __builtin_amdgcn_sched_barrier(0); }
#pragma unroll
            for (int dt = 0; dt < 4; ++dt)
#pragma unroll
                for (int i = 0; i < 16; ++i) S[dt][i] *= dl;
#pragma unroll
            for (int k2 = 0; k2 < 4; ++k2) {
                if (k2 + 1 < 4) SC_LDB(k2 + 1);
                __builtin_amdgcn_sched_barrier(0);
                const bf16x8_t vp = packstep(v[k2 >> 1], k2 & 1);
                if (k2 < 2) o[0] = MFMA32(fb[k2 & 1][0], vp, o[0]);
                o[1] = MFMA32(fb[k2 & 1][1], vp, o[1]);
#pragma unroll
                for (int dt = 0; dt < 4; ++dt) S[dt] = MFMA32(fb[k2 & 1][2 + dt], vp, S[dt]);
                __builtin_amdgcn_sched_barrier(0); }
#undef SC_LDA
#undef SC_LDB
            { LAS unsigned char* ob = Ob + (n & 1) * 16384;
#pragma unroll
              for (int ct = 0; ct < 2; ++ct)
#pragma unroll
                  for (int i = 0; i < 16; ++i) *(LAS bf16_t*)(ob + ((32 * ct + (i & 3) + 8 * (i >> 2) + 4 * (lane >> 5)) * 128 + 32 * w + (lane & 31)) * 2) = bf16r(o[ct][i]); }
            LDS_BARRIER();
        }
        LDS_BARRIER();
    } else {
        const int t2 = F.tid - 256;
        u32x4 stg[15];
#pragma unroll
        for (int k = 0; k < 15; ++k) stg[k] = BLD16(t2 * 16, 4096 * k);
#pragma unroll
        for (int k = 0; k < 15; ++k) { const int off = (t2 + 256 * k) * 16; if (off < DN_LBUF) *(LAS u32x4*)(F.lds + off) = stg[k]; }
        asm volatile("s_waitcnt lgkmcnt(0)" ::: "memory"); __builtin_amdgcn_sched_barrier(0);
#pragma unroll
        for (int k = 0; k < 15; ++k) stg[k] = BLD16(t2 * 16, DR_BYTES + 4096 * k);
        const int zc_ = t2 >> 2, zq_ = t2 & 3;
        f32x4 nw[8];
#pragma unroll
        for (int k = 0; k < 8; ++k) nw[k] = *(const f32x4*)(norm_w + 32 * zq_ + 4 * k);
        const bf16_t* zp = ZD + (size_t)(b * SEQ + zc_) * 2048 + h * 128 + 32 * zq_;
        u32x4 zr[4];
#pragma unroll
        for (int k = 0; k < 4; ++k) zr[k] = (u32x4){0u, 0u, 0u, 0u};
        LDS_BARRIER();
#pragma unroll 1
        for (int n = 0; n < 64; ++n) {
            if (n + 1 < 64) { LAS unsigned char* nb = F.lds + ((n + 1) & 1) * DN_LBUF;
#pragma unroll
                for (int k = 0; k < 15; ++k) { const int off = (t2 + 256 * k) * 16; if (off < DN_LBUF) *(LAS u32x4*)(nb + off) = stg[k]; } }
            if (n + 2 < 64) {
#pragma unroll
                for (int k = 0; k < 15; ++k) stg[k] = BLD16(t2 * 16, (n + 2) * DR_BYTES + 4096 * k); }
            if (n > 0) dn_epilogue(F, Ob + ((n - 1) & 1) * 16384, zr, nw, OD, b * SEQ + (n - 1) * 64, h);
#pragma unroll
            for (int k = 0; k < 4; ++k) zr[k] = *(const u32x4*)(zp + (size_t)n * 64 * 2048 + 8 * k);
            LDS_BARRIER();
        }
        dn_epilogue(F, Ob + 16384, zr, nw, OD, b * SEQ + 63 * 64, h);
        LDS_BARRIER();
    }
#undef BLD16
}

__device__ __forceinline__ void ph_dn_naive(Frame& F, const bf16_t* QKVD, bf16_t* ZD, const float* BAf, const float* convw  , const float* a_log, const float* dt_bias, const float* norm_w) {
    LAS float* sh = (LAS float*)F.lds;
    const int e = F.tid >> 2, dq = F.tid & 3, w8 = F.wave;
    LAS float* qs = sh; LAS float* ks = qs + 128; LAS float* red = qs + 256;
    for (int it = blockIdx.x; it < NB * 16; it += gridDim.x) {
        const int b = it >> 4, h = it & 15;
        float wq[4], wk[4], wv[4];
#pragma unroll
        for (int j = 0; j < 4; ++j) { wq[j] = convw[j * 6144 + h * 128 + e]; wk[j] = convw[j * 6144 + 2048 + h * 128 + e]; wv[j] = convw[j * 6144 + 4096 + h * 128 + e]; }
        const float A = __expf(a_log[h]), dtb = dt_bias[h], nw = norm_w[e];
        float xq[3] = {0.f, 0.f, 0.f}, xk[3] = {0.f, 0.f, 0.f}, xv[3] = {0.f, 0.f, 0.f};
        float S[32];
#pragma unroll
        for (int d = 0; d < 32; ++d) S[d] = 0.f;
        const bf16_t* pq = QKVD + (size_t)b * SEQ * 6144 + h * 128 + e;
        bf16_t* pz = ZD + (size_t)b * SEQ * 2048 + h * 128 + e;
        const float* pba = BAf + (size_t)b * SEQ * 32 + h;
        for (int t = 0; t < SEQ; ++t) {
            const float nq = bf1(pq[0]), nk = bf1(pq[2048]), nv = bf1(pq[4096]);
            const float cq = siluf_(wq[0] * xq[0] + wq[1] * xq[1] + wq[2] * xq[2] + wq[3] * nq);
            const float ck = siluf_(wk[0] * xk[0] + wk[1] * xk[1] + wk[2] * xk[2] + wk[3] * nk);
            const float cv = siluf_(wv[0] * xv[0] + wv[1] * xv[1] + wv[2] * xv[2] + wv[3] * nv);
            xq[0] = xq[1]; xq[1] = xq[2]; xq[2] = nq; xk[0] = xk[1]; xk[1] = xk[2]; xk[2] = nk; xv[0] = xv[1]; xv[1] = xv[2]; xv[2] = nv;
            const float sq = wave_sum(dq ? 0.f : cq * cq), sk = wave_sum(dq ? 0.f : ck * ck);
            if (F.lane == 0) { red[w8 * 2] = sq; red[w8 * 2 + 1] = sk; }
            __syncthreads();
            float ssq = 0.f, ssk = 0.f;
#pragma unroll
            for (int w = 0; w < 8; ++w) { ssq += red[2 * w]; ssk += red[2 * w + 1]; }
            const float qh = cq * (1.0f / sqrtf(ssq + 1e-6f)) * 0.08838834764831845f, kh = ck * (1.0f / sqrtf(ssk + 1e-6f));
            if (dq == 0) { qs[e] = qh; ks[e] = kh; }
            const float bd = pba[0], ad = pba[16];
            const float beta = sigmoidf_(bd);
            const float xs = ad + dtb; const float sp = (xs > 20.f) ? xs : log1pf(__expf(xs));
            const float decay = __expf(-A * sp);
            __syncthreads();
            float dot = 0.f;
#pragma unroll
            for (int d4 = 0; d4 < 8; ++d4) { const f32x4 k4 = *(const LAS f32x4*)(ks + 32 * dq + 4 * d4);
#pragma unroll
                for (int q = 0; q < 4; ++q) { S[4 * d4 + q] *= decay; dot += k4[q] * S[4 * d4 + q]; } }
            dot += __shfl_xor(dot, 1); dot += __shfl_xor(dot, 2);
            const float delta = beta * (cv - dot);
            float o = 0.f;
#pragma unroll
            for (int d4 = 0; d4 < 8; ++d4) { const f32x4 k4 = *(const LAS f32x4*)(ks + 32 * dq + 4 * d4), q4 = *(const LAS f32x4*)(qs + 32 * dq + 4 * d4);
#pragma unroll
                for (int q = 0; q < 4; ++q) { S[4 * d4 + q] += k4[q] * delta; o += q4[q] * S[4 * d4 + q]; } }
            o += __shfl_xor(o, 1); o += __shfl_xor(o, 2);
            const float so = wave_sum(dq ? 0.f : o * o);
            if (F.lane == 0) red[16 + w8] = so;
            __syncthreads();
            float sso = 0.f;
#pragma unroll
            for (int w = 0; w < 8; ++w) sso += red[16 + w];
            if (dq == 0) {
                const float z = bf1(pz[0]);
                const float y = o * (1.0f / sqrtf(sso * (1.0f / 128.f) + EPS)) * nw * siluf_(z);
                pz[0] = (bf16_t)(pk2(y, y) & 0xffffu);
            }
            pq += 6144; pz += 2048; pba += 32;
            __syncthreads();
        }
    }
}

#ifndef REP_SCAN
#define REP_SCAN 1
#endif
#ifndef REP_ATTN
#define REP_ATTN 1
#endif
#ifndef REP_P0
#define REP_P0 1
#endif
#ifndef REP_P1
#define REP_P1 1
#endif
#ifndef REP_P2
#define REP_P2 1
#endif
#ifndef REP_P4
#define REP_P4 1
#endif
#ifndef REP_P6
#define REP_P6 1
#endif
#ifndef REP_P8
#define REP_P8 1
#endif
#ifndef REP_P9
#define REP_P9 1
#endif
#ifndef REP_P10
#define REP_P10 1
#endif
__global__ void __launch_bounds__(NTHREADS, 2) mk_fwd(Args args) {
    extern __shared__ __attribute__((aligned(16))) unsigned char lds_raw[];
    Frame F;
    F.lds = (LAS unsigned char*)lds_raw;
    F.tid = threadIdx.x; F.lane = F.tid & 63; F.wave = __builtin_amdgcn_readfirstlane(F.tid >> 6);
    typedef const __attribute__((address_space(4))) Args* kargs_t;
    kargs_t ap = (kargs_t)__builtin_amdgcn_kernarg_segment_ptr();
    F.ws = ap->ws; F.x = (const float*)ap->in[0]; F.pos = (const int*)ap->in[1]; F.out = ap->out;
    unsigned* ctl = (unsigned*)(F.ws + WS_CTL);
    volatile LAS unsigned* MISC = (volatile LAS unsigned*)(F.lds + MISC_OFF);
#if MK_ONE_LAUNCH
    if (F.tid < 64) MISC[F.tid] = 0u;
    __syncthreads();
    XcdBarrier bar = xcd_barrier_post(ctl + CW_BAR, MISC);
#define GRID_BAR() xcd_barrier(bar)
#else
#define GRID_BAR() do { } while (0)
#endif
    const int lo = ap->ph_lo, hi = ap->ph_hi;
    const int G = (int)gridDim.x, bx = (int)blockIdx.x;
#define XN ((bf16_t*)(F.ws + WS_XN))
#define QA ((bf16_t*)(F.ws + WS_QA))
#define KA ((bf16_t*)(F.ws + WS_KA))
#define VA ((bf16_t*)(F.ws + WS_VA))
#define QKVD ((bf16_t*)(F.ws + WS_QKVD))
#define ZD ((bf16_t*)(F.ws + WS_ZD))
#define GA ((bf16_t*)(F.ws + WS_GA))
#define GD ((bf16_t*)(F.ws + WS_GD))
#define BAf ((float*)(F.ws + WS_BA))
#define ROPE ((float*)(F.ws + WS_ROPE))
#define Y GA
#define OA XN
#define MIX QKVD
#define UF QKVD
#define ACT ((bf16_t*)(F.ws + WS_DN))
#define FO QA
#define OD QKVD

    for (int l = 0; l < DEPTH; ++l) {
        const int pb = l * NPH;
#define IN(p) (lo <= pb + (p) && pb + (p) < hi)
#define REFRAME() do { int t_ = threadIdx.x; asm volatile("" : "+v"(t_)); F.tid = t_; F.lane = t_ & 63; F.wave = __builtin_amdgcn_readfirstlane(t_ >> 6); \
        ap = (kargs_t)__builtin_amdgcn_kernarg_segment_ptr(); asm volatile("" : "+s"(ap)); F.ws = ap->ws; F.x = (const float*)ap->in[0]; F.pos = (const int*)ap->in[1]; F.out = ap->out; } while (0)
#define SEAM(p) do { if (pb + (p) + 1 < hi) GRID_BAR(); } while (0)
#ifndef NO_P0
        if (IN(0)) { REFRAME();
            for (int rep_ = 0; rep_ < REP_P0; ++rep_) { ph_convert_weights(F, ap, l);
             }
            if (l == 0) { ph_rope_table(F); ph_norm_first(F, F.x, (const float*)ap->in[2], XN); }
            SEAM(0);
        }
#endif
#ifndef NO_P1
        if (IN(1)) { REFRAME();
            for (int rep_ = 0; rep_ < REP_P1; ++rep_) { pg8::Gemm g{XN, (const bf16_t*)(F.ws + WT_IN), T, NIN, D}; pg8::StaticOrder S; S.init(T, NIN, G, bx);
            pg8::EpiInProj E{QA, KA, VA, QKVD, ZD, GA, GD, BAf, ROPE};
            pg8::gemm_phase<pg8::EpiInProj, pg8::StaticOrder, true, true>(F.lds, g, S, E);
             }
            SEAM(1);
        }
#endif
#ifndef NO_P2
        if (IN(2)) { REFRAME();
#ifdef MK_DN_NAIVE
            ph_dn_naive(F, QKVD, ZD, BAf, (const float*)ap->in[5] + (size_t)l * 4 * 6144, (const float*)ap->in[6] + l * 16, (const float*)ap->in[7] + l * 16, (const float*)ap->in[8] + l * 128);
#else
            for (int rep_ = 0; rep_ < REP_P2; ++rep_) { ph_dn_prep(F, QKVD, BAf, (const float*)ap->in[5] + (size_t)l * 4 * 6144, (const float*)ap->in[6] + l * 16, (const float*)ap->in[7] + l * 16, F.ws + WS_DN);
 }
            #endif
            SEAM(2);
        }
#endif
#ifndef NO_P3
        if (IN(3)) { REFRAME();
#ifdef MK_DN_NAIVE
            ph_attn(F, QA, OA, KA, VA, (const float*)ap->in[4] + l * 16, bx, G);
#else
            { const int half = G / 2;
              if (bx < half) { for (int rs_ = 0; rs_ < REP_SCAN; ++rs_) for (int it = bx; it < NB * 16; it += half) ph_dn_scan(F, it, ZD, OD, (const float*)ap->in[8] + l * 128, F.ws + WS_DN); }
              else { for (int ra_ = 0; ra_ < REP_ATTN; ++ra_) ph_attn(F, QA, OA, KA, VA, (const float*)ap->in[4] + l * 16, bx - half, G - half); } }
#endif
            SEAM(3);
        }
#endif
#ifndef NO_P4
        if (IN(4)) { REFRAME();
            for (int rep_ = 0; rep_ < REP_P4; ++rep_) { pg8::Gemm g{OA, (const bf16_t*)(F.ws + WT_BA), T, D, D}; pg8::StaticOrder S; S.init(T, D, G, bx);
            pg8::EpiGate<0> E{Y, GA};
            pg8::gemm_phase<pg8::EpiGate<0>, pg8::StaticOrder, true, true>(F.lds, g, S, E);
             }
            SEAM(4);
        }
#endif
#ifndef NO_P5
        if (IN(5)) { REFRAME();
            pg8::Gemm g{OD, (const bf16_t*)(F.ws + WT_BD), T, D, D}; pg8::StaticOrder S; S.init(T, D, G, bx);
            pg8::EpiGate<1> E{Y, GD};
            pg8::gemm_phase<pg8::EpiGate<1>, pg8::StaticOrder, true, true>(F.lds, g, S, E);
            SEAM(5);
        }
#endif
#ifndef NO_P6
        if (IN(6)) { REFRAME();
            for (int rep_ = 0; rep_ < REP_P6; ++rep_) { pg8::Gemm g{Y, (const bf16_t*)(F.ws + WT_OUT), T, D, D}; pg8::StaticOrder S; S.init(T, D, G, bx);
            pg8::EpiPlain E{MIX, D};
            pg8::gemm_phase<pg8::EpiPlain, pg8::StaticOrder, true, true>(F.lds, g, S, E);
             }
            SEAM(6);
        }
#endif
#ifndef NO_P7
        if (IN(7)) { REFRAME();
            ph_norm_res(F, MIX, (const float*)ap->in[12] + (size_t)l * D, (l == 0) ? F.x : (const float*)F.out, F.out, (const float*)ap->in[13] + (size_t)l * D, XN);
            SEAM(7);
        }
#endif
#ifndef NO_P8
        if (IN(8)) { REFRAME();
            for (int rep_ = 0; rep_ < REP_P8; ++rep_) { pg8::Gemm g{XN, (const bf16_t*)(F.ws + WT_UP), T, NUP, D}; pg8::StaticOrder S; S.init(T, NUP, G, bx);
            pg8::EpiPlain E{UF, NUP};
            pg8::gemm_phase<pg8::EpiPlain, pg8::StaticOrder, true, true>(F.lds, g, S, E);
             }
            SEAM(8);
        }
#endif
#ifndef NO_P9
        if (IN(9)) { REFRAME();
            for (int rep_ = 0; rep_ < REP_P9; ++rep_) { ph_ffn_act(F, UF, (const float*)ap->in[15] + (size_t)l * 3 * NUP, (const float*)ap->in[16] + (size_t)l * NUP, ACT);
             }
            SEAM(9);
        }
#endif
#ifndef NO_P10
        if (IN(10)) { REFRAME();
            for (int rep_ = 0; rep_ < REP_P10; ++rep_) { pg8::Gemm g{ACT, (const bf16_t*)(F.ws + WT_DOWN), T, D, DFF}; pg8::StaticOrder S; S.init(T, D, G, bx);
            pg8::EpiPlain E{FO, D};
            pg8::gemm_phase<pg8::EpiPlain, pg8::StaticOrder, true, true>(F.lds, g, S, E);
             }
            SEAM(10);
        }
#endif
#ifndef NO_P11
        if (IN(11)) { REFRAME();
#ifdef MK_PROBE_NORM
            ph_norm_res(F, FO, (const float*)ap->in[18] + (size_t)l * D, (const float*)F.out, (float*)(F.ws + WS_QKVD), (const float*)ap->in[2], (bf16_t*)(F.ws + WS_QKVD + 256 * MiB));
#endif
            ph_norm_res(F, FO, (const float*)ap->in[18] + (size_t)l * D, (const float*)F.out, F.out, (l + 1 < DEPTH) ? (const float*)ap->in[2] + (size_t)(l + 1) * D : nullptr, XN);
            SEAM(11);
        }
#endif
#undef IN
#undef REFRAME
#undef SEAM
    }
}
#undef XN
#undef QA
#undef KA
#undef VA
#undef QKVD
#undef ZD
#undef GA
#undef GD
#undef BAf
#undef ROPE
#undef Y
#undef OA
#undef MIX
#undef UF
#undef ACT
#undef FO
#undef OD

extern "C" void kernel_launch(void* const* d_in, const int* in_sizes, int n_in, void* d_out, int out_size, void* d_ws, size_t ws_size, hipStream_t stream) {
    static int grid = 0;
    if (grid == 0) {
        if (n_in != 19 || out_size != T * D || ws_size < WS_END) { fprintf(stderr, "kernel_launch: unexpected problem shape (n_in %d out %d ws %zu)\n", n_in, out_size, ws_size); grid = -1; return; }
        int dev = 0, cus = 0, per_cu = 0;
        if (hipGetDevice(&dev) != hipSuccess || hipDeviceGetAttribute(&cus, hipDeviceAttributeMultiprocessorCount, dev) != hipSuccess) { grid = -1; return; }
        if (hipFuncSetAttribute((const void*)mk_fwd, hipFuncAttributeMaxDynamicSharedMemorySize, LDS_BYTES) != hipSuccess) { fprintf(stderr, "kernel_launch: hipFuncSetAttribute failed\n"); grid = -1; return; }
        if (hipOccupancyMaxActiveBlocksPerMultiprocessor(&per_cu, (const void*)mk_fwd, NTHREADS, LDS_BYTES) != hipSuccess || per_cu < 1) fprintf(stderr, "kernel_launch: occupancy query reports %d\n", per_cu);
        (void)hipGetLastError();
        grid = cus;
    }
    if (grid < 0) return;
    if (hipMemsetAsync((char*)d_ws + WS_CTL, 0, CTL_ZERO_BYTES, stream) != hipSuccess) return;
    Args a{};
    for (int i = 0; i < 19; ++i) a.in[i] = d_in[i];
    a.out = (float*)d_out; a.ws = (unsigned char*)d_ws;
#if MK_ONE_LAUNCH
    a.ph_lo = 0; a.ph_hi = NPHASES;
    hipLaunchKernelGGL(mk_fwd, dim3(grid), dim3(NTHREADS), LDS_BYTES, stream, a);
#else
    for (int p = 0; p < NPHASES; ++p) { a.ph_lo = p; a.ph_hi = p + 1; hipLaunchKernelGGL(mk_fwd, dim3(grid), dim3(NTHREADS), LDS_BYTES, stream, a);
#ifdef MK_PROBE_DUP_PHASE
        if (p % NPH == MK_PROBE_DUP_PHASE) hipLaunchKernelGGL(mk_fwd, dim3(grid), dim3(NTHREADS), LDS_BYTES, stream, a);
#endif
    }
#endif
}
```

Measured before the change: 22.25 ms.

## Fuse FFN conv-GLU into up-proj epilogue, bf16 residual, half-block barriers in DeltaNet

Fuses the FFN causal depthwise conv, bias and SiLU gating into the up-projection GEMM epilogue. Columns are interleaved gate/value per 128-channel tile, and the conv is computed across rows with DPP lane rotations. Only band-boundary rows go to a small partial/tail buffer that a light fixup phase completes, so the full 2*DFF up-projection intermediate is never written or re-read. It also stores the residual stream as bf16 in the workspace between norms instead of f32, and uses rsq intrinsics in the norms. The DeltaNet phase's workgroup barriers become per-half atomic counters, each with a spin cap. The costs are more epilogue register pressure, lower precision on the residual stream, and risk from the spin-based half barriers.

```diff
diff --git a/kernel.hip b/kernel.hip
--- a/kernel.hip
+++ b/kernel.hip
@@ -117,6 +117,55 @@
                     for (int e = 0; e < 4; ++e) { v0[e] *= sigmoidf_(g0[e]); v1[e] *= sigmoidf_(g1[e]); }
                     if (MODE == 1) { f32x4 y0, y1; unpack8v(*(const u32x4*)(Y + off + bj * HALF), y0, y1); v0 += y0; v1 += y1; }
                     *(u32x4*)(Y + off + bj * HALF) = pack8v(v0, v1); } }
+    }
+};
+
+
+__device__ __forceinline__ float dpp_ror1(float v) { return __builtin_bit_cast(float, __builtin_amdgcn_update_dpp(0, __builtin_bit_cast(int, v), 0x121, 0xf, 0xf, false)); }
+__device__ __forceinline__ float dpp_ror2(float v) { return __builtin_bit_cast(float, __builtin_amdgcn_update_dpp(0, __builtin_bit_cast(int, v), 0x122, 0xf, 0xf, false)); }
+typedef unsigned u32x2e __attribute__((ext_vector_type(2)));
+struct EpiConvGlu {
+    static constexpr bool PERM = true, AFTER_DRAIN = false;
+    bf16_t* ACT; float* PART; float* TAIL; const float* cw; const float* cb;
+    __device__ __forceinline__ void operator()(const f32x4 (&acc)[2][2][4][2], const Unit& u, int wr, int wc, int fr, int fq) const {
+#pragma unroll
+        for (int n = 0; n < 2; ++n) {
+            const int ch = u.pn * 128 + wc * 32 + 8 * fq + 4 * n;
+            f32x4 wg[3], wv[3];
+#pragma unroll
+            for (int j = 0; j < 3; ++j) { wg[j] = *(const f32x4*)(cw + j * 11264 + ch); wv[j] = *(const f32x4*)(cw + j * 11264 + 5632 + ch); }
+            const f32x4 bg = *(const f32x4*)(cb + ch), bv = *(const f32x4*)(cb + 5632 + ch);
+#pragma unroll
+            for (int ai = 0; ai < 2; ++ai) {
+                const int brow0 = u.pm * BM + ai * HALF + wr * 64, gb = brow0 >> 6;
+#pragma unroll
+                for (int m = 0; m < 4; ++m) {
+                    f32x4 g, v;
+#pragma unroll
+                    for (int e = 0; e < 4; ++e) {
+                        const float cg = acc[ai][0][m][n][e], cv = acc[ai][1][m][n][e];
+                        float q1g = 0.f, q2g = 0.f, q1v = 0.f, q2v = 0.f;
+                        if (m > 0) { const float pg = acc[ai][0][m - 1][n][e], pv = acc[ai][1][m - 1][n][e]; q1g = dpp_ror1(pg); q2g = dpp_ror2(pg); q1v = dpp_ror1(pv); q2v = dpp_ror2(pv); }
+                        const float r1g = dpp_ror1(cg), r2g = dpp_ror2(cg), r1v = dpp_ror1(cv), r2v = dpp_ror2(cv);
+                        const float p1g = (fr >= 1) ? r1g : q1g, p2g = (fr >= 2) ? r2g : q2g, p1v = (fr >= 1) ? r1v : q1v, p2v = (fr >= 2) ? r2v : q2v;
+                        g[e] = wg[0][e] * p2g + wg[1][e] * p1g + wg[2][e] * cg + bg[e];
+                        v[e] = wv[0][e] * p2v + wv[1][e] * p1v + wv[2][e] * cv + bv[e];
+                    }
+                    const int row = brow0 + 16 * m + fr;
+                    if (m == 0 && fr < 2) {
+                        float* pp = PART + (size_t)(gb * 2 + fr) * 11264 + ch;
+                        *(f32x4*)pp = g; *(f32x4*)(pp + 5632) = v;
+                    } else {
+                        u32x2e w; w.x = pk2(siluf_(g[0]) * v[0], siluf_(g[1]) * v[1]); w.y = pk2(siluf_(g[2]) * v[2], siluf_(g[3]) * v[3]);
+                        *(u32x2e*)(ACT + (size_t)row * 5632 + ch) = w;
+                    }
+                    if (m == 3 && fr >= 14) {
+                        float* tp = TAIL + (size_t)(gb * 2 + (fr - 14)) * 11264 + ch;
+                        *(f32x4*)tp = acc[ai][0][3][n]; *(f32x4*)(tp + 5632) = acc[ai][1][3][n];
+                    }
+                }
+            }
+        }
     }
 };
 
@@ -265,6 +314,7 @@
 constexpr size_t WS_ZD = 872 * MiB;
 constexpr size_t WS_GA = 1000 * MiB, WS_GD = 1128 * MiB;
 constexpr size_t WS_DN = 1256 * MiB;
+constexpr size_t WS_HTAIL = 1640 * MiB;
 constexpr size_t WS_END = 1834 * MiB;
 constexpr int CW_BAR = 4096;
 constexpr int CW_QUEUE = 16384;
@@ -360,10 +410,11 @@
     return v;
 }
 
-__device__ __forceinline__ void transpose_item(const float* W, int K, int N, bf16_t* WT, LAS float* scr, int item, int lane, bool remap) {
+__device__ __forceinline__ void transpose_item(const float* W, int K, int N, bf16_t* WT, LAS float* scr, int item, int lane, int remap) {
     const int nblk = N / 32, kb = item / nblk, nb = item % nblk, k0 = 64 * kb, n0 = 32 * nb;
     int n0d = n0;
-    if (remap) n0d = (n0 < 9216) ? n0 : ((n0 == 9216) ? 15360 : n0 - 32);
+    if (remap == 1) n0d = (n0 < 9216) ? n0 : ((n0 == 9216) ? 15360 : n0 - 32);
+    if (remap == 2) { const int cch = (n0 < DFF) ? n0 : n0 - DFF; n0d = 256 * (cch >> 7) + ((n0 < DFF) ? 0 : 128) + (cch & 127); }
 #pragma unroll 8
     for (int i = 0; i < 32; ++i) { const int kk = 2 * i + (lane >> 5); scr[kk * 33 + (lane & 31)] = W[(size_t)(k0 + kk) * N + n0 + (lane & 31)]; }
     asm volatile("s_waitcnt lgkmcnt(0)" ::: "memory");
@@ -387,12 +438,12 @@
     const float* w_dn = (const float*)a->in[17] + (size_t)l * DFF * D;
     for (int it = gw; it < NITEMS; it += NGW) {
         int r = it;
-        if (r < I_IN) { transpose_item(w_in, D, NIN_ORIG, (bf16_t*)(F.ws + WT_IN), scr, r, F.lane, true); continue; } r -= I_IN;
-        if (r < I_SQ) { transpose_item(w_ba, D, D, (bf16_t*)(F.ws + WT_BA), scr, r, F.lane, false); continue; } r -= I_SQ;
-        if (r < I_SQ) { transpose_item(w_bd, D, D, (bf16_t*)(F.ws + WT_BD), scr, r, F.lane, false); continue; } r -= I_SQ;
-        if (r < I_SQ) { transpose_item(w_out, D, D, (bf16_t*)(F.ws + WT_OUT), scr, r, F.lane, false); continue; } r -= I_SQ;
-        if (r < I_UP) { transpose_item(w_up, D, NUP, (bf16_t*)(F.ws + WT_UP), scr, r, F.lane, false); continue; } r -= I_UP;
-        transpose_item(w_dn, DFF, D, (bf16_t*)(F.ws + WT_DOWN), scr, r, F.lane, false);
+        if (r < I_IN) { transpose_item(w_in, D, NIN_ORIG, (bf16_t*)(F.ws + WT_IN), scr, r, F.lane, 1); continue; } r -= I_IN;
+        if (r < I_SQ) { transpose_item(w_ba, D, D, (bf16_t*)(F.ws + WT_BA), scr, r, F.lane, 0); continue; } r -= I_SQ;
+        if (r < I_SQ) { transpose_item(w_bd, D, D, (bf16_t*)(F.ws + WT_BD), scr, r, F.lane, 0); continue; } r -= I_SQ;
+        if (r < I_SQ) { transpose_item(w_out, D, D, (bf16_t*)(F.ws + WT_OUT), scr, r, F.lane, 0); continue; } r -= I_SQ;
+        if (r < I_UP) { transpose_item(w_up, D, NUP, (bf16_t*)(F.ws + WT_UP), scr, r, F.lane, 2); continue; } r -= I_UP;
+        transpose_item(w_dn, DFF, D, (bf16_t*)(F.ws + WT_DOWN), scr, r, F.lane, 0);
     }
     { u32x4* z = (u32x4*)(F.ws + WT_IN + (size_t)NIN_ORIG * D * 2); const int n16 = (NIN - NIN_ORIG) * D * 2 / 16;
       for (int i = blockIdx.x * NTHREADS + F.tid; i < n16; i += gridDim.x * NTHREADS) z[i] = (u32x4){0u, 0u, 0u, 0u}; }
@@ -433,7 +484,8 @@
             *(u32x4*)(xn + (size_t)row * D + 512 * j + 8 * F.lane) = o; }
     }
 }
-__device__ __forceinline__ void ph_norm_res(Frame& F, const bf16_t* src, const float* w1, const float* base, float* out, const float* w2, bf16_t* xn) {
+template <bool BB, bool OB>
+__device__ __forceinline__ void ph_norm_res(Frame& F, const bf16_t* src, const float* w1, const void* basev, void* outv, const float* w2, bf16_t* xn) {
     const int gw = blockIdx.x * NWAVES + F.wave, NGW = gridDim.x * NWAVES;
     for (int row = gw; row < T; row += NGW) {
         const size_t ro = (size_t)row * D + 8 * F.lane;
@@ -444,17 +496,21 @@
             v[j][1][0] = bf_lo(s.z); v[j][1][1] = bf_hi(s.z); v[j][1][2] = bf_lo(s.w); v[j][1][3] = bf_hi(s.w);
 #pragma unroll
             for (int e = 0; e < 4; ++e) ss += v[j][0][e] * v[j][0][e] + v[j][1][e] * v[j][1][e]; }
-        const float rstd = 1.0f / sqrtf(wave_sum(ss) * (1.0f / D) + EPS);
+        const float rstd = __builtin_amdgcn_rsqf(wave_sum(ss) * (1.0f / D) + EPS);
         float ss2 = 0.f;
 #pragma unroll
         for (int j = 0; j < 4; ++j) { const f32x4 w0 = *(const f32x4*)(w1 + 512 * j + 8 * F.lane), w1v = *(const f32x4*)(w1 + 512 * j + 8 * F.lane + 4);
-            const f32x4 b0 = *(const f32x4*)(base + ro + 512 * j), b1 = *(const f32x4*)(base + ro + 512 * j + 4);
+            f32x4 b0, b1;
+            if (BB) { const u32x4 s = *(const u32x4*)((const bf16_t*)basev + ro + 512 * j);
+                b0[0] = bf_lo(s.x); b0[1] = bf_hi(s.x); b0[2] = bf_lo(s.y); b0[3] = bf_hi(s.y); b1[0] = bf_lo(s.z); b1[1] = bf_hi(s.z); b1[2] = bf_lo(s.w); b1[3] = bf_hi(s.w); }
+            else { b0 = *(const f32x4*)((const float*)basev + ro + 512 * j); b1 = *(const f32x4*)((const float*)basev + ro + 512 * j + 4); }
             v[j][0] = b0 + v[j][0] * rstd * w0; v[j][1] = b1 + v[j][1] * rstd * w1v;
-            *(f32x4*)(out + ro + 512 * j) = v[j][0]; *(f32x4*)(out + ro + 512 * j + 4) = v[j][1];
+            if (OB) { u32x4 o; o.x = pk2(v[j][0][0], v[j][0][1]); o.y = pk2(v[j][0][2], v[j][0][3]); o.z = pk2(v[j][1][0], v[j][1][1]); o.w = pk2(v[j][1][2], v[j][1][3]); *(u32x4*)((bf16_t*)outv + ro + 512 * j) = o; }
+            else { *(f32x4*)((float*)outv + ro + 512 * j) = v[j][0]; *(f32x4*)((float*)outv + ro + 512 * j + 4) = v[j][1]; }
 #pragma unroll
             for (int e = 0; e < 4; ++e) ss2 += v[j][0][e] * v[j][0][e] + v[j][1][e] * v[j][1][e]; }
         if (w2) {
-            const float rstd2 = 1.0f / sqrtf(wave_sum(ss2) * (1.0f / D) + EPS);
+            const float rstd2 = __builtin_amdgcn_rsqf(wave_sum(ss2) * (1.0f / D) + EPS);
 #pragma unroll
             for (int j = 0; j < 4; ++j) { const f32x4 w0 = *(const f32x4*)(w2 + 512 * j + 8 * F.lane), w1v = *(const f32x4*)(w2 + 512 * j + 8 * F.lane + 4);
                 const f32x4 a0 = v[j][0] * rstd2 * w0, a1 = v[j][1] * rstd2 * w1v;
@@ -500,6 +556,23 @@
             u32x4 w; w.x = pk2(o[0], o[1]); w.y = pk2(o[2], o[3]); w.z = pk2(o[4], o[5]); w.w = pk2(o[6], o[7]);
             *(u32x4*)(ACT + (size_t)(r0 + r) * DFF + ch) = w;
         }
+    }
+}
+
+__device__ __forceinline__ void ph_ffn_fixup(Frame& F, const float* PART, const float* TAIL, const float* cw, bf16_t* ACT) {
+    constexpr int NQ = DFF / 4;
+    for (int idx = blockIdx.x * NTHREADS + F.tid; idx < (T / 64) * 2 * NQ; idx += gridDim.x * NTHREADS) {
+        const int q = idx % NQ, br = idx / NQ, r = br & 1, band = br >> 1, ch = 4 * q;
+        f32x4 g = *(const f32x4*)(PART + (size_t)br * 11264 + ch), v = *(const f32x4*)(PART + (size_t)br * 11264 + 5632 + ch);
+        if ((band & 63) != 0) {
+            const float* t0 = TAIL + (size_t)((band - 1) * 2) * 11264 + ch; const float* t1 = t0 + 11264;
+            const f32x4 w0g = *(const f32x4*)(cw + ch), w1g = *(const f32x4*)(cw + 11264 + ch), w0v = *(const f32x4*)(cw + 5632 + ch), w1v = *(const f32x4*)(cw + 11264 + 5632 + ch);
+            const f32x4 t1g = *(const f32x4*)t1, t1v = *(const f32x4*)(t1 + 5632);
+            if (r == 0) { const f32x4 t0g = *(const f32x4*)t0, t0v = *(const f32x4*)(t0 + 5632); g += w0g * t0g + w1g * t1g; v += w0v * t0v + w1v * t1v; }
+            else { g += w0g * t1g; v += w0v * t1v; }
+        }
+        u32x2 o; o.x = pk2(siluf_(g[0]) * v[0], siluf_(g[1]) * v[1]); o.y = pk2(siluf_(g[2]) * v[2], siluf_(g[3]) * v[3]);
+        *(u32x2*)(ACT + (size_t)(band * 64 + r) * DFF + ch) = o;
     }
 }
 
@@ -655,6 +728,14 @@
     LAS unsigned char* QKS = HB + 64512;
     LAS unsigned char* TIB = HB + 72704;
     LAS float* SC = (LAS float*)(HB + 74752);
+    volatile LAS unsigned* hcnt = (volatile LAS unsigned*)(F.lds + MISC_OFF + 64 + 64 * hb);
+    if (ltid == 0) *hcnt = 0u;
+    LDS_BARRIER();
+#define HALF_BARRIER() do { asm volatile("s_waitcnt lgkmcnt(0)" ::: "memory"); unsigned old_ = 0u; \
+        if (lane == 0) old_ = __hip_atomic_fetch_add((LAS unsigned*)hcnt, 1u, __ATOMIC_RELAXED, __HIP_MEMORY_SCOPE_WORKGROUP); \
+        const unsigned tgt_ = ((unsigned)__builtin_amdgcn_readfirstlane((int)old_) & ~3u) + 4u; unsigned sp_ = 0u; \
+        while ((unsigned)__builtin_amdgcn_readfirstlane((int)*hcnt) < tgt_) { __builtin_amdgcn_s_sleep(1); if (++sp_ > (1u << 22)) break; } \
+        asm volatile("" ::: "memory"); } while (0)
     u32x4 xr[3][7];
 #define DN_LOADRAW(IT) do { const int hp_ = (IT) & 7, cidx_ = (IT) >> 3, h_ = 2 * hp_ + hb, n_ = cidx_ & 63; const int cg_ = ltid & 15, rs_ = ltid >> 4; \
         _Pragma("unroll") for (int sec_ = 0; sec_ < 3; ++sec_) { const int col_ = sec_ * 2048 + h_ * 128 + 8 * cg_; \
@@ -698,7 +779,7 @@
             const float gl = __builtin_bit_cast(float, __builtin_amdgcn_readlane(__builtin_bit_cast(int, gc), 63));
             SC[i] = sigmoidf_(bd); SC[64 + i] = gc; SC[128 + i] = __expf(gc); SC[192 + i] = __expf(gl - gc);
             if (lane == 0) *(float*)(rec + DR_DL) = __expf(gl); }
-        LDS_BARRIER();
+        HALF_BARRIER();
         { const int I = lw, fr = lane & 15, fq = lane >> 4;
           bf16x8_t ak[4], aq[4];
 #pragma unroll
@@ -717,7 +798,7 @@
                   *(LAS bf16_t*)(ABF + (i * 64 + j) * 2) = bf16r(-av);
                   if (J == I) AD[I * 256 + (4 * fq + q) * 16 + fr] = av;
                   *(LAS bf16_t*)(QKS + (i * 64 + j) * 2) = bf16r((j <= i) ? cqk[q] * ex : 0.f); } } }
-        LDS_BARRIER();
+        HALF_BARRIER();
         DN_LAUNDER();
 #pragma unroll
         for (int q4 = 0; q4 < 4; ++q4) { const int p = ltid + 256 * q4, mk = p >> 6, lp = p & 63, hh = lp >> 5, rr = lp & 31, mt = mk >> 3, ks = mk & 7, row = 32 * mt + rr;
@@ -746,7 +827,7 @@
                 t[i] = ((i == cc) ? 1.f : 0.f) - s; }
 #pragma unroll
             for (int m = 0; m < 16; ++m) *(LAS bf16_t*)(TIB + ((I * 16 + m) * 16 + cc) * 2) = bf16r(t[m]); }
-        LDS_BARRIER();
+        HALF_BARRIER();
         DN_LAUNDER();
         { const int fr = lane & 15, fq = lane >> 4;
           const u32x2 z2 = {0u, 0u}; const f32x4 z4 = {0.f, 0.f, 0.f, 0.f};
@@ -790,9 +871,9 @@
                       o.x = pk2(X2[0], X2[1]); o.y = pk2(X2[2], X2[3]); *(LAS u32x2*)(KH + col * 128 + (32 + 4 * fq) * 2) = o;
                       o.x = pk2(X3[0], X3[1]); o.y = pk2(X3[2], X3[3]); *(LAS u32x2*)(KH + col * 128 + (48 + 4 * fq) * 2) = o; }
               }
-              if (pass == 0) LDS_BARRIER();
+              if (pass == 0) HALF_BARRIER();
           } }
-        LDS_BARRIER();
+        HALF_BARRIER();
         DN_LAUNDER();
 #pragma unroll
         for (int q4 = 0; q4 < 4; ++q4) { const int p = ltid + 256 * q4, mk = p >> 6, lp = p & 63, hh = lp >> 5, rr = lp & 31, mt = mk >> 3, ks = mk & 7, row = 32 * mt + rr;
@@ -806,9 +887,11 @@
             for (int gq = 0; gq < 4; ++gq) g[gq] = *(const LAS u32x2*)(KH + e * 128 + (32 * ct + 8 * gq + 4 * hh) * 2);
             u32x4 o0, o1; o0.x = g[0].x; o0.y = g[0].y; o0.z = g[1].x; o0.w = g[1].y; o1.x = g[2].x; o1.y = g[2].y; o1.z = g[3].x; o1.w = g[3].y;
             *(u32x4*)(rec + DR_U + p * 32) = o0; *(u32x4*)(rec + DR_U + p * 32 + 16) = o1; }
-        LDS_BARRIER();
-    }
+        HALF_BARRIER();
+    }
+    LDS_BARRIER();
 #undef DN_LAUNDER
+#undef HALF_BARRIER
 #undef DN_LOADRAW
 }
 
@@ -1075,8 +1158,7 @@
 #define SEAM(p) do { if (pb + (p) + 1 < hi) GRID_BAR(); } while (0)
 #ifndef NO_P0
         if (IN(0)) { REFRAME();
-            for (int rep_ = 0; rep_ < REP_P0; ++rep_) { ph_convert_weights(F, ap, l);
-             }
+            ph_convert_weights(F, ap, l);
             if (l == 0) { ph_rope_table(F); ph_norm_first(F, F.x, (const float*)ap->in[2], XN); }
             SEAM(0);
         }
@@ -1141,22 +1223,23 @@
 #endif
 #ifndef NO_P7
         if (IN(7)) { REFRAME();
-            ph_norm_res(F, MIX, (const float*)ap->in[12] + (size_t)l * D, (l == 0) ? F.x : (const float*)F.out, F.out, (const float*)ap->in[13] + (size_t)l * D, XN);
+            if (l == 0) ph_norm_res<false, true>(F, MIX, (const float*)ap->in[12] + (size_t)l * D, F.x, F.out, (const float*)ap->in[13] + (size_t)l * D, XN);
+            else ph_norm_res<true, true>(F, MIX, (const float*)ap->in[12] + (size_t)l * D, F.out, (l == DEPTH - 1) ? (void*)(F.ws + WS_HTAIL) : (void*)F.out, (const float*)ap->in[13] + (size_t)l * D, XN);
             SEAM(7);
         }
 #endif
 #ifndef NO_P8
         if (IN(8)) { REFRAME();
             for (int rep_ = 0; rep_ < REP_P8; ++rep_) { pg8::Gemm g{XN, (const bf16_t*)(F.ws + WT_UP), T, NUP, D}; pg8::StaticOrder S; S.init(T, NUP, G, bx);
-            pg8::EpiPlain E{UF, NUP};
-            pg8::gemm_phase<pg8::EpiPlain, pg8::StaticOrder, true, true>(F.lds, g, S, E);
+            pg8::EpiConvGlu E{ACT, (float*)(F.ws + WS_QKVD), (float*)(F.ws + WS_QKVD + 64 * MiB), (const float*)ap->in[15] + (size_t)l * 3 * NUP, (const float*)ap->in[16] + (size_t)l * NUP};
+            pg8::gemm_phase<pg8::EpiConvGlu, pg8::StaticOrder, true, true>(F.lds, g, S, E);
              }
             SEAM(8);
         }
 #endif
 #ifndef NO_P9
         if (IN(9)) { REFRAME();
-            for (int rep_ = 0; rep_ < REP_P9; ++rep_) { ph_ffn_act(F, UF, (const float*)ap->in[15] + (size_t)l * 3 * NUP, (const float*)ap->in[16] + (size_t)l * NUP, ACT);
+            for (int rep_ = 0; rep_ < REP_P9; ++rep_) { ph_ffn_fixup(F, (const float*)(F.ws + WS_QKVD), (const float*)(F.ws + WS_QKVD + 64 * MiB), (const float*)ap->in[15] + (size_t)l * 3 * NUP, ACT);
              }
             SEAM(9);
         }
@@ -1172,10 +1255,8 @@
 #endif
 #ifndef NO_P11
         if (IN(11)) { REFRAME();
-#ifdef MK_PROBE_NORM
-            ph_norm_res(F, FO, (const float*)ap->in[18] + (size_t)l * D, (const float*)F.out, (float*)(F.ws + WS_QKVD), (const float*)ap->in[2], (bf16_t*)(F.ws + WS_QKVD + 256 * MiB));
-#endif
-            ph_norm_res(F, FO, (const float*)ap->in[18] + (size_t)l * D, (const float*)F.out, F.out, (l + 1 < DEPTH) ? (const float*)ap->in[2] + (size_t)(l + 1) * D : nullptr, XN);
+            if (l + 1 < DEPTH) ph_norm_res<true, true>(F, FO, (const float*)ap->in[18] + (size_t)l * D, F.out, F.out, (const float*)ap->in[2] + (size_t)(l + 1) * D, XN);
+            else ph_norm_res<true, false>(F, FO, (const float*)ap->in[18] + (size_t)l * D, F.ws + WS_HTAIL, F.out, nullptr, XN);
             SEAM(11);
         }
 #endif
```

New measurement: 21.16 ms. -4.9%, faster.
